# Kernel tuning notes

Measured on AMD Instinct MI355X. Metric: run time of the kernel, lower is better.

## Reference

```python
"""Interleaved hybrid backbone for a flow-matching generator over latent tokens.

Layer i uses token mixer (i mod 2): 0 -> multi-scale pooling mixer (PoolFormer style),
1 -> multi-head latent attention (DeepSeek-V3 style, low-rank q/kv, decoupled 2-D axial
rotary key). Every layer is followed by a dense SwiGLU FFN. Every sub-layer uses sandwich
RMSNorm with adaLN shift/scale/gate from SiLU(c) (latent) or SiLU(c_ctx) (context).
Context tokens are an un-noised prefix through the same weights: they read only context,
while latent tokens read context + latent.

Inputs:  x (BATCH, SEQ, D_MODEL), c (BATCH, D_MODEL), ctx (BATCH, CTX_LEN, D_MODEL),
         c_ctx (D_MODEL,), plus per-layer parameters.
Output:  latent stream (BATCH, SEQ, D_MODEL).
"""
import jax, jax.numpy as jnp
from jax import lax

D_MODEL = 2048
BATCH = 2
SEQ = 8192
DEPTH = 4

GRID_W = 64
CTX_LEN = 256
N_MIXERS = 2
N_POOL_LAYERS = (DEPTH + 1) // 2
N_MLA_LAYERS = DEPTH // 2
POOL_WINDOWS = (2, 4, 8, 16)
POOL_GROUPS = len(POOL_WINDOWS)
POOL_GW = D_MODEL // POOL_GROUPS
N_HEADS = 16
Q_LORA = 512
KV_LORA = 512
QK_NOPE = 128
ROPE_DIM = 64
AXIS_DIM = ROPE_DIM // 2
V_DIM = 128
QK_DIM = QK_NOPE + ROPE_DIM
ATTN_SCALE = QK_DIM ** -0.5
ROPE_BASE = 10000.0
Q_BLOCK = 128
D_FF = ((8 * D_MODEL // 3 + 255) // 256) * 256
RMS_EPS = 1e-6
N_MOD = 6


def rmsnorm(x, g):
    xf = x.astype(jnp.float32)
    xf = xf * lax.rsqrt(jnp.mean(xf * xf, axis=-1, keepdims=True) + RMS_EPS)
    return (xf * g.astype(jnp.float32)).astype(x.dtype)


def modulate(h, shift, scale):
    return h * (1.0 + scale) + shift


def swiglu(u, w1, w3, w2):
    return (jax.nn.silu(u @ w1) * (u @ w3)) @ w2


def axial_rope_tables(L):
    """cos/sin of shape (L, 2, AXIS_DIM//2): axis 0 = row angles, axis 1 = column angles."""
    rows = L // GRID_W
    row = jnp.repeat(jnp.arange(rows, dtype=jnp.float32), GRID_W)
    col = jnp.tile(jnp.arange(GRID_W, dtype=jnp.float32), rows)
    inv = ROPE_BASE ** (-jnp.arange(0, AXIS_DIM, 2, dtype=jnp.float32) / AXIS_DIM)
    ang = jnp.stack([row[:, None] * inv, col[:, None] * inv], axis=1)
    return jnp.cos(ang), jnp.sin(ang)


def apply_axial_rope(x, cos, sin):
    """x: (B, L, [H,] ROPE_DIM); first half of dims rotated by row, second by column."""
    extra = x.ndim - 3
    half = AXIS_DIM // 2
    xs = x.reshape(x.shape[:-1] + (2, 2, half))
    bshape = (cos.shape[0],) + (1,) * extra + (2, half)
    c = cos.reshape(bshape).astype(x.dtype)
    s = sin.reshape(bshape).astype(x.dtype)
    x1, x2 = xs[..., 0, :], xs[..., 1, :]
    out = jnp.stack([x1 * c - x2 * s, x2 * c + x1 * s], axis=-2)
    return out.reshape(x.shape)


def pool_mixer(u, w, scale):
    """Multi-scale centred mean pooling minus identity, per-group linear map, channel scale.
    u: (B, L, D); w: (G, GW, GW); scale: (D,)."""
    B, L, D = u.shape
    t = jnp.arange(L)
    uf = u.astype(jnp.float32)
    csum = jnp.concatenate([jnp.zeros((B, 1, D), jnp.float32), lax.cumsum(uf, axis=1)], axis=1)
    outs = []
    for g, win in enumerate(POOL_WINDOWS):
        lo = jnp.clip(t - win // 2, 0, L)
        hi = jnp.clip(t + win // 2, 0, L)
        cs_g = csum[..., g * POOL_GW:(g + 1) * POOL_GW]
        cnt = (hi - lo).astype(jnp.float32)[None, :, None]
        outs.append((cs_g[:, hi] - cs_g[:, lo]) / cnt - uf[..., g * POOL_GW:(g + 1) * POOL_GW])
    pooled = jnp.stack(outs, axis=2).astype(u.dtype)
    y = jnp.einsum('blgc,gcd->blgd', pooled, w).reshape(B, L, D)
    return y * scale


def mla_queries(u, w_dq, q_norm, w_uq):
    B, L, _ = u.shape
    q = (rmsnorm(u @ w_dq, q_norm) @ w_uq).reshape(B, L, N_HEADS, QK_DIM)
    return q[..., :QK_NOPE], q[..., QK_NOPE:]


def mla_keys_values(u, w_dkv, kv_norm, w_ukv):
    B, L, _ = u.shape
    ckv = u @ w_dkv
    c_kv, k_rope = ckv[..., :KV_LORA], ckv[..., KV_LORA:]
    kv = (rmsnorm(c_kv, kv_norm) @ w_ukv).reshape(B, L, N_HEADS, QK_NOPE + V_DIM)
    return kv[..., :QK_NOPE], k_rope, kv[..., QK_NOPE:]


def attend(q_nope, q_rope, k_nope, k_rope, v):
    """q_*: (B, Q, H, .); k_nope, v: (B, K, H, .); k_rope shared over heads: (B, K, ROPE_DIM)."""
    s = jnp.einsum('bqhd,bkhd->bhqk', q_nope, k_nope) + jnp.einsum('bqhr,bkr->bhqk', q_rope, k_rope)
    p = jax.nn.softmax(s.astype(jnp.float32) * ATTN_SCALE, axis=-1).astype(v.dtype)
    return jnp.einsum('bhqk,bkhd->bqhd', p, v)


def blocked_attention(q_nope, q_rope, k_nope, k_rope, v):
    """Dense bidirectional attention swept over 128-query blocks."""
    B, L = q_nope.shape[:2]
    nb = L // Q_BLOCK

    def blocks(a):
        return jnp.moveaxis(a.reshape((B, nb, Q_BLOCK) + a.shape[2:]), 1, 0)

    out = lax.map(lambda qs: attend(qs[0], qs[1], k_nope, k_rope, v), (blocks(q_nope), blocks(q_rope)))
    return jnp.moveaxis(out, 0, 1).reshape(B, L, N_HEADS * V_DIM)


def mla_mixer(u, uc, cos, sin, w_dqkv, q_norm, w_uq, kv_norm, w_ukv, w_o, ctx_out):
    w_dq, w_dkv = w_dqkv[:, :Q_LORA], w_dqkv[:, Q_LORA:]
    qn, qr = mla_queries(u, w_dq, q_norm, w_uq)
    kn, kr, v = mla_keys_values(u, w_dkv, kv_norm, w_ukv)
    qr = apply_axial_rope(qr, cos, sin)
    kr = apply_axial_rope(kr, cos, sin)
    kn_c, kr_c, v_c = mla_keys_values(uc, w_dkv, kv_norm, w_ukv)
    k_nope = jnp.concatenate([kn_c, kn], axis=1)
    k_rope = jnp.concatenate([kr_c, kr], axis=1)
    vv = jnp.concatenate([v_c, v], axis=1)
    y = blocked_attention(qn, qr, k_nope, k_rope, vv) @ w_o
    yc = None
    if ctx_out:
        B, C = uc.shape[:2]
        qn_c, qr_c = mla_queries(uc, w_dq, q_norm, w_uq)
        yc = attend(qn_c, qr_c, kn_c, kr_c, v_c).reshape(B, C, N_HEADS * V_DIM) @ w_o
    return y, yc


def setup_inputs(seed: int = 0) -> dict:
    key = jax.random.key(seed)
    ks = jax.random.split(key, 18)
    D = D_MODEL

    def nrm(k, shape, scale):
        return jax.random.normal(k, shape, jnp.float32) * scale

    return {
        "x": nrm(ks[0], (BATCH, SEQ, D), 1.0),
        "c": nrm(ks[1], (BATCH, D), 1.0),
        "ctx": nrm(ks[2], (BATCH, CTX_LEN, D), 1.0),
        "c_ctx": nrm(ks[3], (D,), 1.0),
        "ada_w": nrm(ks[4], (DEPTH, D, N_MOD * D), 0.5 * D ** -0.5),
        "ada_b": nrm(ks[5], (DEPTH, N_MOD * D), 0.01),
        "norm_g": 1.0 + nrm(ks[6], (DEPTH, 4, D), 0.05),
        "pool_w": nrm(ks[7], (N_POOL_LAYERS, POOL_GROUPS, POOL_GW, POOL_GW), POOL_GW ** -0.5),
        "pool_scale": 1.0 + nrm(ks[8], (N_POOL_LAYERS, D), 0.1),
        "mla_w_dqkv": nrm(ks[9], (N_MLA_LAYERS, D, Q_LORA + KV_LORA + ROPE_DIM), D ** -0.5),
        "mla_q_norm": 1.0 + nrm(ks[10], (N_MLA_LAYERS, Q_LORA), 0.05),
        "mla_w_uq": nrm(ks[11], (N_MLA_LAYERS, Q_LORA, N_HEADS * QK_DIM), Q_LORA ** -0.5),
        "mla_kv_norm": 1.0 + nrm(ks[12], (N_MLA_LAYERS, KV_LORA), 0.05),
        "mla_w_ukv": nrm(ks[13], (N_MLA_LAYERS, KV_LORA, N_HEADS * (QK_NOPE + V_DIM)), KV_LORA ** -0.5),
        "mla_w_o": nrm(ks[14], (N_MLA_LAYERS, N_HEADS * V_DIM, D), (N_HEADS * V_DIM) ** -0.5),
        "ffn_w1": nrm(ks[15], (DEPTH, D, D_FF), D ** -0.5),
        "ffn_w3": nrm(ks[16], (DEPTH, D, D_FF), D ** -0.5),
        "ffn_w2": nrm(ks[17], (DEPTH, D_FF, D), D_FF ** -0.5),
    }


def reference(x, c, ctx, c_ctx, ada_w, ada_b, norm_g, pool_w, pool_scale, mla_w_dqkv, mla_q_norm,
              mla_w_uq, mla_kv_norm, mla_w_ukv, mla_w_o, ffn_w1, ffn_w3, ffn_w2):
    L = x.shape[1]
    cos, sin = axial_rope_tables(L)
    s_lat = jax.nn.silu(c)[:, None, :]
    s_ctx = jax.nn.silu(c_ctx)[None, None, :]
    h, hc = x, ctx
    for i in range(DEPTH):
        ctx_out = i < DEPTH - 1
        use_pool = i % N_MIXERS == 0
        j = i // N_MIXERS
        mod = jnp.split(s_lat @ ada_w[i] + ada_b[i], N_MOD, axis=-1)
        mod_c = jnp.split(s_ctx @ ada_w[i] + ada_b[i], N_MOD, axis=-1)
        u = modulate(rmsnorm(h, norm_g[i, 0]), mod[0], mod[1])
        if use_pool:
            y = pool_mixer(u, pool_w[j], pool_scale[j])
            if ctx_out:
                uc = modulate(rmsnorm(hc, norm_g[i, 0]), mod_c[0], mod_c[1])
                yc = pool_mixer(uc, pool_w[j], pool_scale[j])
        else:
            uc = modulate(rmsnorm(hc, norm_g[i, 0]), mod_c[0], mod_c[1])
            y, yc = mla_mixer(u, uc, cos, sin, mla_w_dqkv[j], mla_q_norm[j], mla_w_uq[j],
                              mla_kv_norm[j], mla_w_ukv[j], mla_w_o[j], ctx_out)
        h = h + mod[2] * rmsnorm(y, norm_g[i, 1])
        u = modulate(rmsnorm(h, norm_g[i, 2]), mod[3], mod[4])
        h = h + mod[5] * rmsnorm(swiglu(u, ffn_w1[i], ffn_w3[i], ffn_w2[i]), norm_g[i, 3])
        if ctx_out:
            hc = hc + mod_c[2] * rmsnorm(yc, norm_g[i, 1])
            uc = modulate(rmsnorm(hc, norm_g[i, 2]), mod_c[3], mod_c[4])
            hc = hc + mod_c[5] * rmsnorm(swiglu(uc, ffn_w1[i], ffn_w3[i], ffn_w2[i]), norm_g[i, 3])
    return h
```

## Files before the change

kernel.hip:

```cpp
#include <hip/hip_runtime.h>
#include <cstdio>
#include <cstdint>

#ifndef MK_PER_PHASE
#define MK_PER_PHASE 0
#endif

#define LAS __attribute__((address_space(3)))
#define GAS __attribute__((address_space(1)))
typedef unsigned short bf16_t;
typedef short bf16x8 __attribute__((ext_vector_type(8)));
typedef short s16x4 __attribute__((ext_vector_type(4)));
typedef float f32x4 __attribute__((ext_vector_type(4)));
typedef float f32x2 __attribute__((ext_vector_type(2)));
typedef float f32x16 __attribute__((ext_vector_type(16)));
typedef unsigned u32x4 __attribute__((ext_vector_type(4)));
typedef unsigned u32x2 __attribute__((ext_vector_type(2)));

constexpr int D = 2048, SEQ = 8192, NB = 2, CTXL = 256, TL = NB * SEQ, TC = NB * CTXL, T = TL + TC;
constexpr int DFF = 5632, NH = 16, QKD = 192, NOPE = 128, ROPED = 64, VD = 128, QL = 512, KVL = 512;
constexpr int NDQKV = 1280;
constexpr int NQ = NH * QKD, NKV = NH * (NOPE + VD), NUP = NQ + NKV;
constexpr int NMOD = 6 * D;
constexpr float RMS_EPS = 1e-6f;
constexpr int NWAVES = 8, NTHREADS = 512;

__device__ __forceinline__ unsigned cvt_pk_bf16(float lo, float hi) { unsigned r; asm volatile("v_cvt_pk_bf16_f32 %0, %1, %2" : "=v"(r) : "v"(lo), "v"(hi)); return r; }
__device__ __forceinline__ float bf_lo(unsigned w) { return __uint_as_float(w << 16); }
__device__ __forceinline__ float bf_hi(unsigned w) { return __uint_as_float(w & 0xffff0000u); }
__device__ __forceinline__ float wave_sum(float v) {
#pragma unroll
    for (int o = 1; o < 64; o <<= 1) v += __shfl_xor(v, o);
    return v;
}

namespace pg8 {
constexpr int BM = 256, BK = 64, HALF = 128, HTB = HALF * BK * 2, STAGE_BYTES = 8 * HTB, NXCD = 8, WGM = 8;
__host__ __device__ __forceinline__ int lds_byte(int r, int c) { const int st = (r >> 4) * 2 + (c >> 5), rr = r & 15, cc = c & 31, ob = rr * 64 + cc * 2; return st * 1024 + (ob ^ (((ob >> 9) & 1) << 5)); }
__host__ __device__ __forceinline__ void stage_rc(int b, int& R, int& C) { const int st = b / 1024, sb = b % 1024, swz = sb ^ (((sb >> 9) & 1) << 5); R = (st >> 1) * 16 + swz / 64; C = (st & 1) * 32 + (swz % 64) / 2; }
__host__ __device__ __forceinline__ int perm32(int rho) { const int n = rho >> 4, i = rho & 15; return 8 * (i >> 2) + 4 * n + (i & 3); }

struct Unit { int pm, pn; };
struct Gemm { const bf16_t* A; const bf16_t* Bt; int M, N, K, lda, ldb; };

struct StaticOrder {
    int nM, nN, nwg, G, c;
    __host__ __device__ void init(int M, int N, int G_, int c_) { nM = M / BM; nN = N / BM; nwg = nM * nN; G = G_; c = c_; }
    __host__ __device__ bool next(int i, Unit& u) const {
        const long L = (long)i * G + c; if (L >= nwg) return false;
        int wgid = (int)L; { const int q = nwg / NXCD, r = nwg % NXCD, xcd = wgid % NXCD, off = wgid / NXCD; wgid = (xcd < r ? xcd * (q + 1) : r * (q + 1) + (xcd - r) * q) + off; }
        const int nig = WGM * nN, gid = wgid / nig, fm = gid * WGM, gsz = (nM - fm) < WGM ? (nM - fm) : WGM;
        u.pm = fm + ((wgid % nig) % gsz); u.pn = (wgid % nig) / gsz; return true;
    }
};

template <class Epi, class Sched, bool ALIGN_EPI = true>
__device__ __forceinline__ void gemm_phase(LAS unsigned char* lds, const Gemm g, const Sched& S, const Epi& E) {
    int tid = threadIdx.x; asm volatile("" : "+v"(tid));
    const int wid = __builtin_amdgcn_readfirstlane(tid >> 6), lane = tid & 63, wr = wid >> 2, wc = wid & 3, fr = lane & 15, fq = lane >> 4;
    const int K = g.K, nt = K / BK;
    unsigned voffA[2], voffB[2];
#pragma unroll
    for (int i = 0; i < 2; ++i) { int R, C; stage_rc(tid * 16 + i * 8192, R, C); const int Rb = (R & ~31) + perm32(R & 31);
        voffA[i] = (unsigned)(R * g.lda + C) * 2u; voffB[i] = (unsigned)(Rb * g.ldb + C) * 2u; }
    const size_t kstep = (size_t)(BK * 2);
    const size_t hstepA = (size_t)HALF * g.lda * 2, hstepB = (size_t)HALF * g.ldb * 2;
    const size_t tstepA = 2 * hstepA, tstepB = 2 * hstepB;
    const unsigned ldsw = (unsigned)wid * 1024u;
    const int aoff = lds_byte(wr * 64 + fr, fq * 8), boff = lds_byte(wc * 32 + fr, fq * 8);
#define PG8_SA(b, h) (((b) * 2 + (h)) * HTB)
#define PG8_SB(b, h) ((4 + (b) * 2 + (h)) * HTB)
#define PG8_STAGE(bufoff, gbase, voff) do { _Pragma("unroll") for (int _i = 0; _i < 2; ++_i) \
        __builtin_amdgcn_global_load_lds((const unsigned*)((const char*)(gbase) + (voff)[_i]), (LAS unsigned*)(lds + (bufoff) + ldsw + _i * 8192), 16, 0, 0); } while (0)
#define PG8_LDA(dst, b, h) do { _Pragma("unroll") for (int m = 0; m < 4; ++m) _Pragma("unroll") for (int k = 0; k < 2; ++k) dst[m][k] = *(const LAS bf16x8*)(lds + PG8_SA(b, h) + aoff + m * 2048 + k * 1024); } while (0)
#define PG8_LDB(dst, b, h) do { _Pragma("unroll") for (int n = 0; n < 2; ++n) _Pragma("unroll") for (int k = 0; k < 2; ++k) dst[n][k] = *(const LAS bf16x8*)(lds + PG8_SB(b, h) + boff + n * 2048 + k * 1024); } while (0)
#define PG8_MMA(ai, bj, At, Bt) do { __builtin_amdgcn_s_setprio(1); _Pragma("unroll") for (int m = 0; m < 4; ++m) _Pragma("unroll") for (int n = 0; n < 2; ++n) _Pragma("unroll") for (int k = 0; k < 2; ++k) \
        acc[ai][bj][m][n] = __builtin_amdgcn_mfma_f32_16x16x32_bf16(Bt[n][k], At[m][k], acc[ai][bj][m][n], 0, 0, 0); __builtin_amdgcn_s_setprio(0); } while (0)
#define PG8_WAIT_V(n) asm volatile("s_waitcnt vmcnt(" #n ")" ::: "memory")
#define PG8_WAIT_L(n) asm volatile("s_waitcnt lgkmcnt(" #n ")" ::: "memory")
#define PG8_BAR __builtin_amdgcn_s_barrier()
#define PG8_SCHED __builtin_amdgcn_sched_barrier(0)
    Unit cur, nxt; int ui = 0;
    if (!S.next(0, cur)) return;
    f32x4 acc[2][2][4][2];
#pragma unroll
    for (int a = 0; a < 2; ++a)
#pragma unroll
        for (int b = 0; b < 2; ++b)
#pragma unroll
            for (int m = 0; m < 4; ++m)
#pragma unroll
                for (int n = 0; n < 2; ++n) acc[a][b][m][n] = (f32x4){0.f, 0.f, 0.f, 0.f};
    bf16x8 At[4][2], B0[2][2], B1[2][2];
    const char* cA = (const char*)g.A + (size_t)cur.pm * tstepA + (size_t)E.a_off(cur.pn) * 2; const char* cB = (const char*)g.Bt + (size_t)cur.pn * tstepB;
    PG8_STAGE(PG8_SB(0, 0), cB, voffB); PG8_STAGE(PG8_SB(0, 1), cB + hstepB, voffB); PG8_STAGE(PG8_SA(0, 0), cA, voffA); PG8_STAGE(PG8_SA(0, 1), cA + hstepA, voffA);
    if (wr == 1) PG8_BAR;
    PG8_WAIT_V(2); PG8_BAR;
    PG8_STAGE(PG8_SB(1, 0), cB + kstep, voffB); PG8_STAGE(PG8_SA(1, 0), cA + kstep, voffA); PG8_STAGE(PG8_SB(1, 1), cB + hstepB + kstep, voffB);
    PG8_WAIT_V(6); PG8_BAR;
    for (;;) {
        const bool has_next = S.next(ui + 1, nxt);
        const char* nA = has_next ? (const char*)g.A + (size_t)nxt.pm * tstepA + (size_t)E.a_off(nxt.pn) * 2 : cA; const char* nB = has_next ? (const char*)g.Bt + (size_t)nxt.pn * tstepB : cB;
        for (int t = 0; t < nt; t += 2) {
            const bool last = (t == nt - 2);
            const char* a1 = cA + (size_t)(t + 1) * kstep;
            const char* a2 = last ? nA : cA + (size_t)(t + 2) * kstep; const char* b2 = last ? nB : cB + (size_t)(t + 2) * kstep;
            const char* a3 = a2 + kstep; const char* b3 = b2 + kstep;
            PG8_LDB(B0, 0, 0); PG8_LDB(B1, 0, 1); PG8_SCHED; PG8_LDA(At, 0, 0); PG8_STAGE(PG8_SA(1, 1), a1 + hstepA, voffA);
            PG8_WAIT_V(8); PG8_WAIT_L(0); PG8_BAR; PG8_MMA(0, 0, At, B0); PG8_MMA(0, 1, At, B1); PG8_BAR; PG8_SCHED;
            PG8_LDA(At, 0, 1); PG8_STAGE(PG8_SB(0, 0), b2, voffB); PG8_STAGE(PG8_SB(0, 1), b2 + hstepB, voffB); PG8_STAGE(PG8_SA(0, 0), a2, voffA);
            PG8_WAIT_V(8); PG8_WAIT_L(0); PG8_BAR; PG8_MMA(1, 0, At, B0); PG8_MMA(1, 1, At, B1); PG8_BAR; PG8_SCHED;
            PG8_LDB(B0, 1, 0); PG8_LDB(B1, 1, 1); PG8_SCHED; PG8_LDA(At, 1, 0); PG8_STAGE(PG8_SA(0, 1), a2 + hstepA, voffA);
            PG8_WAIT_V(8); PG8_WAIT_L(0); PG8_BAR; PG8_MMA(0, 0, At, B0); PG8_MMA(0, 1, At, B1); PG8_BAR; PG8_SCHED;
            PG8_LDA(At, 1, 1); PG8_STAGE(PG8_SB(1, 0), b3, voffB); PG8_STAGE(PG8_SB(1, 1), b3 + hstepB, voffB); PG8_STAGE(PG8_SA(1, 0), a3, voffA);
            PG8_WAIT_V(8); PG8_WAIT_L(0); PG8_BAR; PG8_MMA(1, 0, At, B0); PG8_MMA(1, 1, At, B1); PG8_BAR; PG8_SCHED;
        }
        if constexpr (ALIGN_EPI) { if (wr == 0) PG8_BAR; }
        E(acc, cur, wr, wc, fr, fq);
        if (!has_next) break;
#pragma unroll
        for (int a = 0; a < 2; ++a)
#pragma unroll
            for (int b = 0; b < 2; ++b)
#pragma unroll
                for (int m = 0; m < 4; ++m)
#pragma unroll
                    for (int n = 0; n < 2; ++n) acc[a][b][m][n] = (f32x4){0.f, 0.f, 0.f, 0.f};
        cur = nxt; cA = nA; cB = nB; ++ui;
        if constexpr (ALIGN_EPI) { if (wr == 1) PG8_BAR; }
    }
    PG8_WAIT_V(0);
    if constexpr (!ALIGN_EPI) { if (wr == 0) PG8_BAR; }
    PG8_BAR;
#undef PG8_SA
#undef PG8_SB
#undef PG8_STAGE
#undef PG8_LDA
#undef PG8_LDB
#undef PG8_MMA
#undef PG8_WAIT_V
#undef PG8_WAIT_L
#undef PG8_BAR
#undef PG8_SCHED
}

struct EpiStore {
    bf16_t* O; int ldc; float* ssq0; float* ssq1; int split0, split1; int a_grp_tiles, a_grp_off;
    __device__ __forceinline__ int a_off(int pn) const { return a_grp_tiles ? (pn / a_grp_tiles) * a_grp_off : 0; }
    __device__ __forceinline__ void operator()(const f32x4 (&acc)[2][2][4][2], const Unit& u, int wr, int wc, int fr, int fq) const {
        const int row0 = u.pm * BM + wr * 64 + fr, col0 = u.pn * BM + wc * 32 + 8 * fq;
        float* ssq = u.pn < split0 ? ssq0 : (u.pn < split1 ? ssq1 : nullptr);
#pragma unroll
        for (int ai = 0; ai < 2; ++ai)
#pragma unroll
            for (int m = 0; m < 4; ++m) { const int row = row0 + ai * HALF + m * 16; bf16_t* rowp = O + (size_t)row * ldc + col0; float s = 0.f;
#pragma unroll
                for (int bj = 0; bj < 2; ++bj) { const f32x4 v0 = acc[ai][bj][m][0], v1 = acc[ai][bj][m][1];
                    s += (v0[0] * v0[0] + v0[1] * v0[1]) + (v0[2] * v0[2] + v0[3] * v0[3]) + (v1[0] * v1[0] + v1[1] * v1[1]) + (v1[2] * v1[2] + v1[3] * v1[3]);
                    u32x4 w; w.x = cvt_pk_bf16(v0[0], v0[1]); w.y = cvt_pk_bf16(v0[2], v0[3]); w.z = cvt_pk_bf16(v1[0], v1[1]); w.w = cvt_pk_bf16(v1[2], v1[3]);
                    *(u32x4*)(rowp + bj * HALF) = w; }
                if (ssq) { s += __shfl_xor(s, 16); s += __shfl_xor(s, 32); if (fq == 0) unsafeAtomicAdd(ssq + row, s); } }
    }
};
struct EpiSwiGLU {
    bf16_t* O; int ldc;
    __device__ __forceinline__ int a_off(int) const { return 0; }
    __device__ __forceinline__ void operator()(const f32x4 (&acc)[2][2][4][2], const Unit& u, int wr, int wc, int fr, int fq) const {
        const int row0 = u.pm * BM + wr * 64 + fr, col0 = u.pn * HALF + wc * 32 + 8 * fq;
#pragma unroll
        for (int ai = 0; ai < 2; ++ai)
#pragma unroll
            for (int m = 0; m < 4; ++m) { const int row = row0 + ai * HALF + m * 16; float gv[8];
#pragma unroll
                for (int n = 0; n < 2; ++n)
#pragma unroll
                    for (int j = 0; j < 4; ++j) { const float a = acc[ai][0][m][n][j], b = acc[ai][1][m][n][j]; gv[n * 4 + j] = a * __builtin_amdgcn_rcpf(1.f + __expf(-a)) * b; }
                u32x4 w; w.x = cvt_pk_bf16(gv[0], gv[1]); w.y = cvt_pk_bf16(gv[2], gv[3]); w.z = cvt_pk_bf16(gv[4], gv[5]); w.w = cvt_pk_bf16(gv[6], gv[7]);
                *(u32x4*)(O + (size_t)row * ldc + col0) = w; }
    }
};
struct EpiUp {
    bf16_t* Q; bf16_t* KV; const float* ssq_q; const float* ssq_kv;
    __device__ __forceinline__ int a_off(int pn) const { return pn < NQ / BM ? 0 : QL; }
    __device__ __forceinline__ void operator()(const f32x4 (&acc)[2][2][4][2], const Unit& u, int wr, int wc, int fr, int fq) const {
        const bool isq = u.pn < NQ / BM; const int ldc = isq ? NQ : NKV; bf16_t* O = isq ? Q : KV; const float* ssq = isq ? ssq_q : ssq_kv;
        const int row0 = u.pm * BM + wr * 64 + fr, col0 = (isq ? u.pn : u.pn - NQ / BM) * BM + wc * 32 + 8 * fq;
#pragma unroll
        for (int ai = 0; ai < 2; ++ai)
#pragma unroll
            for (int m = 0; m < 4; ++m) { const int row = row0 + ai * HALF + m * 16; bf16_t* rowp = O + (size_t)row * ldc + col0;
                const float rs = __builtin_amdgcn_rsqf(ssq[row] * (1.f / 512.f) + RMS_EPS);
#pragma unroll
                for (int bj = 0; bj < 2; ++bj) { const f32x4 v0 = acc[ai][bj][m][0] * rs, v1 = acc[ai][bj][m][1] * rs;
                    u32x4 w; w.x = cvt_pk_bf16(v0[0], v0[1]); w.y = cvt_pk_bf16(v0[2], v0[3]); w.z = cvt_pk_bf16(v1[0], v1[1]); w.w = cvt_pk_bf16(v1[2], v1[3]);
                    *(u32x4*)(rowp + bj * HALF) = w; } }
    }
};
}
namespace att {
constexpr int QBLK = 32, KVBLK = 64;
constexpr float SCALE = 0.07216878364870322f;
constexpr float THR = 8.f;
#ifndef ATT_SDEPTH
#define ATT_SDEPTH 1
#endif
constexpr int SDEPTH = ATT_SDEPTH;
constexpr int SHM_V = KVBLK * VD * 2, SHM_K = KVBLK * QKD * 2;
constexpr int LDS_BYTES = 2 * SHM_V + 2 * SHM_K + NWAVES * 64 * 4;
#define KOFF(row, ch) ((row) * 384 + ((((ch) ^ (((row) >> 1) & 7))) << 4))
#define SBAR() __builtin_amdgcn_sched_barrier(0)
__device__ __forceinline__ int crow(int r, int hi) { return (r & 3) + 8 * (r >> 2) + 4 * hi; }

__device__ __forceinline__ void partialSM(f32x16& p0, f32x16& p1, float& m_reg, float& mn, float& alpha) {
    constexpr float C = SCALE * 1.4426950408889634f;
    float pmax = p0[0];
#pragma unroll
    for (int r = 1; r < 16; ++r) pmax = fmaxf(pmax, p0[r]);
#pragma unroll
    for (int r = 0; r < 16; ++r) pmax = fmaxf(pmax, p1[r]);
    { auto rr = __builtin_amdgcn_permlane32_swap(__float_as_uint(pmax), __float_as_uint(pmax), false, false);
      pmax = fmaxf(__uint_as_float(rr[0]), __uint_as_float(rr[1])); }
    if (__builtin_expect(__all(pmax - m_reg <= THR / SCALE), 1)) { mn = m_reg; alpha = 1.f; }
    else { mn = fmaxf(m_reg, pmax); alpha = __builtin_amdgcn_exp2f((m_reg - mn) * C); m_reg = mn; }
    const float mnC = -mn * C;
#pragma unroll
    for (int r = 0; r < 16; ++r) p0[r] = fmaf(p0[r], C, mnC);
#pragma unroll
    for (int r = 0; r < 16; ++r) p1[r] = fmaf(p1[r], C, mnC);
#pragma unroll
    for (int r = 0; r < 16; ++r) p0[r] = __builtin_amdgcn_exp2f(p0[r]);
}
__device__ __forceinline__ void finishSM(f32x16& p0, f32x16& p1, float alpha, float& l_reg, bf16x8& pa0, bf16x8& pa1, bf16x8& pa2, bf16x8& pa3) {
#pragma unroll
    for (int r = 0; r < 16; ++r) p1[r] = __builtin_amdgcn_exp2f(p1[r]);
    float ps = 0;
#pragma unroll
    for (int r = 0; r < 16; ++r) ps += p0[r];
#pragma unroll
    for (int r = 0; r < 16; ++r) ps += p1[r];
    { auto rr = __builtin_amdgcn_permlane32_swap(__float_as_uint(ps), __float_as_uint(ps), false, false);
      ps = __uint_as_float(rr[0]) + __uint_as_float(rr[1]); }
    l_reg = l_reg * alpha + ps;
#define PK4(P, BASE, OUT) do { unsigned a0 = cvt_pk_bf16(P[BASE + 0], P[BASE + 1]), a1 = cvt_pk_bf16(P[BASE + 2], P[BASE + 3]);   \
    unsigned b0 = cvt_pk_bf16(P[BASE + 4], P[BASE + 5]), b1 = cvt_pk_bf16(P[BASE + 6], P[BASE + 7]);                              \
    auto r0 = __builtin_amdgcn_permlane32_swap(a0, b0, false, false); auto r1 = __builtin_amdgcn_permlane32_swap(a1, b1, false, false); \
    u32x4 w = {r0[0], r1[0], r0[1], r1[1]}; OUT = *reinterpret_cast<bf16x8*>(&w); } while (0)
    PK4(p0, 0, pa0); PK4(p0, 8, pa1); PK4(p1, 0, pa2); PK4(p1, 8, pa3);
#undef PK4
}
__device__ __forceinline__ void qkt(f32x16& p0, f32x16& p1, const char* Ks, const bf16x8* qr, int r32, int hi) {
    p0 = f32x16{}; p1 = f32x16{};
    const int x = (r32 >> 1) & 7; int kb[4];
#pragma unroll
    for (int d = 0; d < 4; ++d) kb[d] = r32 * 384 + (((2 * d + hi) ^ x) << 4);
#pragma unroll
    for (int d0 = 0; d0 < 12; ++d0) { const int q = d0 >> 2, d = d0 & 3;
        const bf16x8 b0 = *reinterpret_cast<const bf16x8*>(Ks + kb[d] + q * 128);
        const bf16x8 b1 = *reinterpret_cast<const bf16x8*>(Ks + kb[d] + q * 128 + 32 * 384);
        p0 = __builtin_amdgcn_mfma_f32_32x32x16_bf16(b0, qr[d0], p0, 0, 0, 0);
        p1 = __builtin_amdgcn_mfma_f32_32x32x16_bf16(b1, qr[d0], p1, 0, 0, 0); }
}
__device__ __forceinline__ int v_st(int k, int c) { const int kk = (k & ~0xC) | ((k & 4) << 1) | ((k & 8) >> 1); return ((kk >> 3) * 4 + (c >> 5)) * 512 + ((kk & 7) * 32 + (c & 31)) * 2; }
__device__ __forceinline__ int v_rd_base(int lane) { return ((lane & 3) << 3) | (((lane >> 2) & 3) << 6) | (((lane >> 4) & 1) << 5) | (((lane >> 5) & 1) << 8); }
constexpr int v_rd_off(int d0, int ks, int half) { return d0 * 512 + ks * 4096 + half * 2048; }
template <int OFF> __device__ __forceinline__ s16x4 tr_read(int vb) {
    s16x4 r; asm volatile("ds_read_b64_tr_b16 %0, %1 offset:%2" : "=&v"(r) : "v"(vb), "i"(OFF) : "memory"); return r;
}
template <int D0> __device__ __forceinline__ void pv_one(f32x16& od, int vb, bf16x8 pa0, bf16x8 pa1, bf16x8 pa2, bf16x8 pa3) {
    const s16x4 l0 = tr_read<v_rd_off(D0, 0, 0)>(vb), h0 = tr_read<v_rd_off(D0, 0, 1)>(vb), l1 = tr_read<v_rd_off(D0, 1, 0)>(vb), h1 = tr_read<v_rd_off(D0, 1, 1)>(vb);
    const s16x4 l2 = tr_read<v_rd_off(D0, 2, 0)>(vb), h2 = tr_read<v_rd_off(D0, 2, 1)>(vb), l3 = tr_read<v_rd_off(D0, 3, 0)>(vb), h3 = tr_read<v_rd_off(D0, 3, 1)>(vb);
    asm volatile("s_waitcnt lgkmcnt(0)" ::: "memory"); SBAR();
#define PK(L, H) (bf16x8){L[0], L[1], L[2], L[3], H[0], H[1], H[2], H[3]}
    od = __builtin_amdgcn_mfma_f32_32x32x16_bf16(pa0, PK(l0, h0), od, 0, 0, 0);
    od = __builtin_amdgcn_mfma_f32_32x32x16_bf16(pa1, PK(l1, h1), od, 0, 0, 0);
    od = __builtin_amdgcn_mfma_f32_32x32x16_bf16(pa2, PK(l2, h2), od, 0, 0, 0);
    od = __builtin_amdgcn_mfma_f32_32x32x16_bf16(pa3, PK(l3, h3), od, 0, 0, 0);
#undef PK
}
__device__ __forceinline__ void pv_d0(f32x16* o, int vb, bf16x8 pa0, bf16x8 pa1, bf16x8 pa2, bf16x8 pa3) {
    pv_one<0>(o[0], vb, pa0, pa1, pa2, pa3); pv_one<1>(o[1], vb, pa0, pa1, pa2, pa3); pv_one<2>(o[2], vb, pa0, pa1, pa2, pa3); pv_one<3>(o[3], vb, pa0, pa1, pa2, pa3);
}
__device__ __forceinline__ void rope8(bf16x8& x1, bf16x8& x2, const float* tab) {
    u32x4 a = *reinterpret_cast<u32x4*>(&x1), b = *reinterpret_cast<u32x4*>(&x2), oa, ob;
#pragma unroll
    for (int w = 0; w < 4; ++w) {
        const f32x4 cs = *reinterpret_cast<const f32x4*>(tab + 4 * w);
        const float a0 = bf_lo(a[w]), a1 = bf_hi(a[w]), b0 = bf_lo(b[w]), b1 = bf_hi(b[w]);
        oa[w] = cvt_pk_bf16(a0 * cs[0] - b0 * cs[1], a1 * cs[2] - b1 * cs[3]);
        ob[w] = cvt_pk_bf16(b0 * cs[0] + a0 * cs[1], b1 * cs[2] + a1 * cs[3]);
    }
    x1 = *reinterpret_cast<bf16x8*>(&oa); x2 = *reinterpret_cast<bf16x8*>(&ob);
}

struct Unit { const bf16_t* Qb; const bf16_t* KVh; bf16_t* Ob; int kb_lat, nt_lat, kb_ctx, NT, qpos0; };

__device__ __forceinline__ void attn_unit(const Unit& U, const bf16_t* __restrict__ KR, const float* __restrict__ ropetab, char* lds) {
    int tid = threadIdx.x; asm volatile("" : "+v"(tid));
    const int wid = tid >> 6, lane = tid & 63, r32 = lane & 31, hi = lane >> 5;
    char* V_lds = lds; char* K_lds = lds + 2 * SHM_V;
    float* wsf = (float*)(lds + 2 * SHM_V + 2 * SHM_K) + wid * 64; float* li_l = wsf; float* al_l = wsf + 32;
    float m_reg = -1e30f, l_reg = 0; f32x16 o[4] = {}; bf16x8 qr[12];
    const bf16_t* Qw = U.Qb + (size_t)(wid * QBLK + r32) * NQ + hi * 8;
#pragma unroll
    for (int d0 = 0; d0 < 12; ++d0) qr[d0] = *reinterpret_cast<const bf16x8*>(Qw + d0 * 16);
    if (U.qpos0 >= 0) { const int t = U.qpos0 + wid * QBLK + r32, pr = t >> 6, pc = t & 63;
        rope8(qr[8], qr[9], ropetab + (pr * 16 + hi * 8) * 2); rope8(qr[10], qr[11], ropetab + (pc * 16 + hi * 8) * 2); }
    const int sr = tid >> 4, sc = (tid & 15) * 8, vst0 = v_st(sr, sc), vst1 = v_st(32 + sr, sc);
    const int rr = tid >> 3, rc = (tid & 7) * 8;
    const unsigned vo0 = (unsigned)(sr * NKV + sc) * 2u, vo1 = (unsigned)((32 + sr) * NKV + sc) * 2u, vo2 = (unsigned)(rr * ROPED + rc) * 2u;
    const int kst0 = KOFF(sr, tid & 15), kst1 = KOFF(32 + sr, tid & 15), kst2 = KOFF(rr, 16 + (tid & 7));
    const int vb0 = (int)(uintptr_t)V_lds + v_rd_base(lane);
    struct { bf16x8 vs0, vs1, ks0, ks1, ks2; } sr_[SDEPTH];
    const int nt_lat = U.nt_lat, kb_lat = U.kb_lat, kb_ctx = U.kb_ctx - 64 * nt_lat, NT = U.NT;
    const bf16_t* KVh = U.KVh;
#define KROW(j) (((j) < nt_lat ? kb_lat : kb_ctx) + 64 * (j))
#define SLOAD(i, k0) do { const char* _kv = (const char*)KVh + (size_t)(k0) * (NKV * 2); const char* _kr = (const char*)KR + (size_t)(k0) * (ROPED * 2); \
    sr_[i].vs0 = *reinterpret_cast<const bf16x8*>(_kv + vo0 + NOPE * 2); sr_[i].vs1 = *reinterpret_cast<const bf16x8*>(_kv + vo1 + NOPE * 2); \
    sr_[i].ks0 = *reinterpret_cast<const bf16x8*>(_kv + vo0); sr_[i].ks1 = *reinterpret_cast<const bf16x8*>(_kv + vo1); \
    sr_[i].ks2 = *reinterpret_cast<const bf16x8*>(_kr + vo2); } while (0)
#define SWRITE(b, i) do { *(bf16x8*)(V_lds + (b) * SHM_V + vst0) = sr_[i].vs0; *(bf16x8*)(V_lds + (b) * SHM_V + vst1) = sr_[i].vs1; \
    *(bf16x8*)(K_lds + (b) * SHM_K + kst0) = sr_[i].ks0; *(bf16x8*)(K_lds + (b) * SHM_K + kst1) = sr_[i].ks1; *(bf16x8*)(K_lds + (b) * SHM_K + kst2) = sr_[i].ks2; } while (0)
#define SWAIT() do { if constexpr (SDEPTH == 2) asm volatile("s_waitcnt vmcnt(5)" ::: "memory"); else asm volatile("s_waitcnt vmcnt(0)" ::: "memory"); } while (0)
#define RESC(a) do { if (__any((a) < 1.f)) { if (hi == 0) al_l[r32] = (a); asm volatile("s_waitcnt lgkmcnt(0)" ::: "memory"); \
    _Pragma("unroll") for (int d = 0; d < 4; ++d) _Pragma("unroll") for (int r = 0; r < 16; ++r) o[d][r] *= al_l[crow(r, hi)]; } } while (0)
    f32x16 pA0, pA1, pB0, pB1; float mnA, mnB, alA, alB; bf16x8 pa0, pa1, pa2, pa3;
    constexpr int SE = 0, SO = SDEPTH - 1;
    SLOAD(SE, KROW(0)); asm volatile("s_waitcnt vmcnt(0)" ::: "memory"); SWRITE(0, SE); __syncthreads();
    qkt(pA0, pA1, K_lds, qr, r32, hi); partialSM(pA0, pA1, m_reg, mnA, alA);
    SLOAD(SO, KROW(1)); if constexpr (SDEPTH == 2) { if (2 < NT) SLOAD(SE, KROW(2)); }
    SWAIT(); SWRITE(1, SO); __syncthreads();
    for (int j = 1; j + 1 < NT; j += 2) {
        SBAR(); qkt(pB0, pB1, K_lds + SHM_K, qr, r32, hi);
        finishSM(pA0, pA1, alA, l_reg, pa0, pa1, pa2, pa3); SBAR();
        SLOAD(SO, KROW(j + SDEPTH)); SBAR();
        pv_d0(o, vb0, pa0, pa1, pa2, pa3); partialSM(pB0, pB1, m_reg, mnB, alB);
        __syncthreads(); SWAIT(); SWRITE(0, SE);
        RESC(alB); __syncthreads();
        SBAR(); qkt(pA0, pA1, K_lds, qr, r32, hi);
        finishSM(pB0, pB1, alB, l_reg, pa0, pa1, pa2, pa3); SBAR();
        if (SDEPTH == 1 || j + 3 < NT) SLOAD(SE, KROW(j + 1 + SDEPTH)); SBAR();
        pv_d0(o, vb0 + SHM_V, pa0, pa1, pa2, pa3); partialSM(pA0, pA1, m_reg, mnA, alA);
        __syncthreads(); SWAIT(); SWRITE(1, SO);
        RESC(alA); __syncthreads();
    }
    SBAR(); qkt(pB0, pB1, K_lds + SHM_K, qr, r32, hi);
    finishSM(pA0, pA1, alA, l_reg, pa0, pa1, pa2, pa3); SBAR();
    pv_d0(o, vb0, pa0, pa1, pa2, pa3); partialSM(pB0, pB1, m_reg, mnB, alB);
    __syncthreads(); RESC(alB);
    finishSM(pB0, pB1, alB, l_reg, pa0, pa1, pa2, pa3); SBAR();
    pv_d0(o, vb0 + SHM_V, pa0, pa1, pa2, pa3);
    if (hi == 0) li_l[r32] = l_reg; asm volatile("s_waitcnt lgkmcnt(0)" ::: "memory");
    float rli[16];
#pragma unroll
    for (int r = 0; r < 16; ++r) rli[r] = __builtin_amdgcn_rcpf(li_l[crow(r, hi)]);
    bf16_t* Ow = U.Ob + (size_t)(wid * QBLK) * D;
#pragma unroll
    for (int r = 0; r < 16; ++r) { const int orow = crow(r, hi);
#pragma unroll
        for (int d0 = 0; d0 < 4; ++d0) Ow[(size_t)orow * D + d0 * 32 + r32] = (bf16_t)(cvt_pk_bf16(o[d0][r] * rli[r], 0.f) & 0xffffu); }
    __syncthreads();
#undef KROW
#undef SLOAD
#undef SWRITE
#undef SWAIT
#undef RESC
}
}
constexpr size_t MiB = 1u << 20;
constexpr size_t WS_CTL = 0;
constexpr size_t WS_MOD = 64 * 1024;
constexpr size_t WS_SSQ = 1 * MiB;
constexpr size_t CTL_ZERO_BYTES = 3 * MiB;
constexpr size_t WS_ROPE = 3 * MiB;
constexpr size_t WS_W13 = 4 * MiB;
constexpr size_t WS_W2 = 180 * MiB;
constexpr size_t WS_WPOOL = 268 * MiB;
constexpr size_t WS_WDQKV = 272 * MiB;
constexpr size_t WS_WUP = 282 * MiB;
constexpr size_t WS_WO = 296 * MiB;
constexpr size_t WS_H = 312 * MiB;
constexpr size_t WS_U = 444 * MiB;
constexpr size_t WS_Y = 510 * MiB;
constexpr size_t WS_P = 576 * MiB;
constexpr size_t WS_G = 642 * MiB;
constexpr size_t WS_CQKV = 824 * MiB;
constexpr size_t WS_Q = 866 * MiB;
constexpr size_t WS_KV = 965 * MiB;
constexpr size_t WS_KR = 1097 * MiB;
constexpr size_t WS_END = 1100 * MiB;
static_assert(WS_W13 + (size_t)4 * 11264 * 2048 * 2 <= WS_W2 && WS_W2 + (size_t)4 * 2048 * 5632 * 2 <= WS_WPOOL && WS_H + (size_t)T * D * 4 <= WS_U && WS_U + (size_t)T * D * 2 <= WS_Y, "ws map");
static_assert(WS_G + (size_t)T * DFF * 2 <= WS_CQKV && WS_CQKV + (size_t)T * NDQKV * 2 <= WS_Q && WS_Q + (size_t)T * NQ * 2 <= WS_KV && WS_KV + (size_t)T * NKV * 2 <= WS_KR && WS_KR + (size_t)T * ROPED * 2 <= WS_END, "ws map");
static_assert(WS_MOD + (size_t)4 * 3 * NMOD * 4 <= WS_SSQ && WS_SSQ + (size_t)16 * T * 4 <= CTL_ZERO_BYTES, "ctl map");
constexpr int CW_TMO = 0, CW_BAR = 4096;

constexpr int RING_BYTES = 131072, MISC_OFF = RING_BYTES, LDS_BYTES = 147456;
static_assert(att::LDS_BYTES <= RING_BYTES, "attention LDS");

#define XB_TMO      128
#define XB_XCNT(j)  (256  + 64 * (j))
#define XB_XSUB(j)  (1280 + 64 * (j))
#define XB_XGEN(j)  (2304 + 64 * (j))
#define XB_TOP      3328
#define XB_TOPGEN   3392
#define XCD_BAR_WORDS 3456
#define XB_SPIN_CAP (1u << 22)
__device__ __forceinline__ unsigned xb_ld(unsigned* p)              { return __hip_atomic_load(p, __ATOMIC_RELAXED, __HIP_MEMORY_SCOPE_AGENT); }
__device__ __forceinline__ unsigned xb_add(unsigned* p, unsigned v) { return __hip_atomic_fetch_add(p, v, __ATOMIC_RELAXED, __HIP_MEMORY_SCOPE_AGENT); }
__device__ __forceinline__ unsigned xb_xcc_id() { return (unsigned)__builtin_amdgcn_s_getreg((3 << 11) | 20) & 0xFu; }
#define XB_SPIN(cond, bar) do { unsigned _sp = 0; while (cond) { __builtin_amdgcn_s_sleep(1); \
    if ((++_sp & 255u) == 0u) { if (xb_ld(&(bar)[XB_TMO])) break; if (_sp > XB_SPIN_CAP) { atomicAdd(&(bar)[XB_TMO], 1u); break; } } } } while (0)
struct XcdBarrier { unsigned* bar; unsigned x; volatile LAS unsigned* st; };
__device__ __forceinline__ XcdBarrier xcd_barrier_post(unsigned* bar, volatile LAS unsigned* st) {
    XcdBarrier b; b.bar = bar; b.x = xb_xcc_id(); b.st = st;
    if (threadIdx.x == 0) (void)xb_add(&bar[XB_XCNT(b.x)], 1u);
    return b;
}
__device__ __forceinline__ void xcd_barrier_complete(unsigned* bar, unsigned x, unsigned& nloc, unsigned& nx) {
    const unsigned G = gridDim.x * gridDim.y * gridDim.z;
    unsigned sum, cnt, mine, sp = 0u;
    for (;;) {
        sum = 0u; cnt = 0u; mine = 0u;
#pragma unroll
        for (unsigned j = 0; j < 16; ++j) { const unsigned c = xb_ld(&bar[XB_XCNT(j)]); sum += c; cnt += (c > 0u) ? 1u : 0u; mine = (j == x) ? c : mine; }
        if (sum == G) break;
        __builtin_amdgcn_s_sleep(1);
        if ((++sp & 255u) == 0u) { if (xb_ld(&bar[XB_TMO])) break; if (sp > XB_SPIN_CAP) { atomicAdd(&bar[XB_TMO], 1u); break; } }
    }
    nloc = mine > 0u ? mine : 1u; nx = cnt > 0u ? cnt : 1u;
}
__device__ __forceinline__ void xcd_barrier(const XcdBarrier& b) {
    asm volatile("s_waitcnt vmcnt(0)" ::: "memory");
    __syncthreads();
    if (threadIdx.x == 0) {
        unsigned* bar = b.bar;
        __builtin_amdgcn_s_waitcnt(0);
        unsigned nloc = b.st[0], nx = b.st[1];
        if (nloc == 0u) { xcd_barrier_complete(bar, b.x, nloc, nx); b.st[0] = nloc; b.st[1] = nx; }
        const unsigned old = xb_add(&bar[XB_XSUB(b.x)], 1u);
        const unsigned gen = old / nloc;
        if (old + 1u == (gen + 1u) * nloc) {
            __builtin_amdgcn_fence(__ATOMIC_RELEASE, "agent");
            asm volatile("s_waitcnt vmcnt(0)" ::: "memory");
            const unsigned og = xb_add(&bar[XB_TOP], 1u);
            const unsigned tg = og / nx;
            if (og + 1u == (tg + 1u) * nx) xb_add(&bar[XB_TOPGEN], 1u);
            else XB_SPIN(xb_ld(&bar[XB_TOPGEN]) == tg, bar);
            __builtin_amdgcn_fence(__ATOMIC_ACQUIRE, "agent");
            xb_add(&bar[XB_XGEN(b.x)], 1u);
            asm volatile("s_waitcnt vmcnt(0)" ::: "memory");
        } else {
            XB_SPIN(xb_ld(&bar[XB_XGEN(b.x)]) == gen, bar);
            __builtin_amdgcn_fence(__ATOMIC_ACQUIRE, "agent");
            asm volatile("s_waitcnt vmcnt(0)" ::: "memory");
        }
    }
    __syncthreads();
}

#define LDS_WAIT() asm volatile("s_waitcnt lgkmcnt(0)" ::: "memory")
__device__ __forceinline__ void tr_item(const float* __restrict__ W, int ldw, int k0, int n0, bf16_t* __restrict__ WT, int ldt, int drow0, const float* __restrict__ ksc, const float* __restrict__ nsc, LAS float* scr, int lane) {
    const float ns = nsc ? nsc[n0 + (lane & 31)] : 1.f;
#pragma unroll 8
    for (int i = 0; i < 32; ++i) { const int kk = 2 * i + (lane >> 5); float v = W[(size_t)(k0 + kk) * ldw + n0 + (lane & 31)] * ns; if (ksc) v *= ksc[k0 + kk]; scr[kk * 33 + (lane & 31)] = v; }
    LDS_WAIT(); asm volatile("" ::: "memory");
    const int c = lane & 7;
#pragma unroll
    for (int j = 0; j < 4; ++j) { const int n = (lane >> 3) + 8 * j; const LAS float* s = scr + (8 * c) * 33 + n;
        u32x4 o; o.x = cvt_pk_bf16(s[0 * 33], s[1 * 33]); o.y = cvt_pk_bf16(s[2 * 33], s[3 * 33]); o.z = cvt_pk_bf16(s[4 * 33], s[5 * 33]); o.w = cvt_pk_bf16(s[6 * 33], s[7 * 33]);
        *(u32x4*)(WT + (size_t)(drow0 + n) * ldt + k0 + 8 * c) = o; }
    LDS_WAIT(); asm volatile("" ::: "memory");
}

struct In {
    const float *x, *c, *ctx, *c_ctx, *ada_w, *ada_b, *norm_g, *pool_w, *pool_scale, *w_dqkv, *q_norm, *w_uq, *kv_norm, *w_ukv, *w_o, *w1, *w3, *w2;
};

__device__ __forceinline__ void prologue(const In& I, unsigned char* ws, LAS unsigned char* lds, int gw, int ngw, int wave, int lane, int gtid, int ngt) {
    LAS float* scr = (LAS float*)(lds + wave * 16384);
    bf16_t* W13 = (bf16_t*)(ws + WS_W13); bf16_t* W2 = (bf16_t*)(ws + WS_W2); bf16_t* WPOOL = (bf16_t*)(ws + WS_WPOOL); bf16_t* WDQKV = (bf16_t*)(ws + WS_WDQKV);
    bf16_t* WUP = (bf16_t*)(ws + WS_WUP); bf16_t* WO = (bf16_t*)(ws + WS_WO);
    constexpr int I_F = (D / 64) * (DFF / 32);
    constexpr int I_P = (512 / 64) * (512 / 32);
    constexpr int I_DQ = (D / 64) * (1088 / 32);
    constexpr int I_UQ = (QL / 64) * (NQ / 32), I_UKV = (KVL / 64) * (NKV / 32);
    constexpr int I_O = (D / 64) * (D / 32);
    constexpr int N_FFN = 12 * I_F, N_POOL = 8 * I_P, N_DQ = 2 * I_DQ, N_UQ = 2 * I_UQ, N_UKV = 2 * I_UKV, N_O = 2 * I_O;
    constexpr int NITEMS = N_FFN + N_POOL + N_DQ + N_UQ + N_UKV + N_O;
    for (int it = gw; it < NITEMS; it += ngw) {
        int r = it;
        if (r < N_FFN) { const int l = r / (3 * I_F), q = r % (3 * I_F), which = q / I_F, item = q % I_F;
            if (which < 2) { const int nblk = DFF / 32, kb = item / nblk, nb = item % nblk, n0 = nb * 32;
                tr_item((which ? I.w3 : I.w1) + (size_t)l * D * DFF, DFF, kb * 64, n0, W13 + (size_t)l * 2 * DFF * D, D, 256 * (n0 >> 7) + 128 * which + (n0 & 127), nullptr, nullptr, scr, lane); }
            else { const int nblk = D / 32, kb = item / nblk, nb = item % nblk;
                tr_item(I.w2 + (size_t)l * DFF * D, D, kb * 64, nb * 32, W2 + (size_t)l * D * DFF, DFF, nb * 32, nullptr, nullptr, scr, lane); }
            continue; }
        r -= N_FFN;
        if (r < N_POOL) { const int jg = r / I_P, item = r % I_P, j = jg >> 2, g = jg & 3, nblk = 512 / 32, kb = item / nblk, nb = item % nblk;
            tr_item(I.pool_w + (size_t)jg * 512 * 512, 512, kb * 64, nb * 32, WPOOL + (size_t)j * D * 512, 512, g * 512 + nb * 32, nullptr, I.pool_scale + j * D + g * 512, scr, lane); continue; }
        r -= N_POOL;
        if (r < N_DQ) { const int j = r / I_DQ, item = r % I_DQ, nblk = 1088 / 32, kb = item / nblk, nb = item % nblk;
            tr_item(I.w_dqkv + (size_t)j * D * 1088, 1088, kb * 64, nb * 32, WDQKV + (size_t)j * NDQKV * D, D, nb * 32, nullptr, nullptr, scr, lane); continue; }
        r -= N_DQ;
        if (r < N_UQ) { const int j = r / I_UQ, item = r % I_UQ, nblk = NQ / 32, kb = item / nblk, nb = item % nblk;
            tr_item(I.w_uq + (size_t)j * QL * NQ, NQ, kb * 64, nb * 32, WUP + (size_t)j * NUP * 512, 512, nb * 32, I.q_norm + j * QL, nullptr, scr, lane); continue; }
        r -= N_UQ;
        if (r < N_UKV) { const int j = r / I_UKV, item = r % I_UKV, nblk = NKV / 32, kb = item / nblk, nb = item % nblk;
            tr_item(I.w_ukv + (size_t)j * KVL * NKV, NKV, kb * 64, nb * 32, WUP + (size_t)j * NUP * 512, 512, NQ + nb * 32, I.kv_norm + j * KVL, nullptr, scr, lane); continue; }
        r -= N_UKV;
        { const int j = r / I_O, item = r % I_O, nblk = D / 32, kb = item / nblk, nb = item % nblk;
            tr_item(I.w_o + (size_t)j * D * D, D, kb * 64, nb * 32, WO + (size_t)j * D * D, D, nb * 32, nullptr, nullptr, scr, lane); }
    }
    { constexpr int PER = (NDQKV - 1088) * D / 8;
        for (int i = gtid; i < 2 * PER; i += ngt) { const int j = i / PER, q = i % PER; *(u32x4*)(WDQKV + (size_t)j * NDQKV * D + (size_t)1088 * D + (size_t)q * 8) = (u32x4){0u, 0u, 0u, 0u}; } }
    if (gtid < 128 * 16) { const int pos = gtid >> 4, f = gtid & 15; const float inv = powf(10000.f, -(float)(2 * f) / 32.f), ang = (float)pos * inv;
        float* tab = (float*)(ws + WS_ROPE); tab[gtid * 2] = cosf(ang); tab[gtid * 2 + 1] = sinf(ang); }
    { float* MOD = (float*)(ws + WS_MOD); constexpr int NSTRIP = NMOD / 256, KSPL = 16, KLEN = D / KSPL;
        for (int task = gw; task < 4 * NSTRIP * KSPL; task += ngw) { const int ks = task % KSPL, st = (task / KSPL) % NSTRIP, l = task / (KSPL * NSTRIP), k0 = ks * KLEN;
            float sv[3][2];
#pragma unroll
            for (int h = 0; h < 2; ++h) { const int k = k0 + h * 64 + lane; const float c0 = I.c[k], c1 = I.c[D + k], c2 = I.c_ctx[k];
                sv[0][h] = c0 / (1.f + __expf(-c0)); sv[1][h] = c1 / (1.f + __expf(-c1)); sv[2][h] = c2 / (1.f + __expf(-c2)); }
            const float* wp = I.ada_w + ((size_t)l * D + k0) * NMOD + st * 256 + lane * 4;
            f32x4 a0 = {0.f, 0.f, 0.f, 0.f}, a1 = a0, a2 = a0;
#pragma unroll
            for (int h = 0; h < 2; ++h)
#pragma unroll 8
                for (int kk = 0; kk < 64; ++kk) { const f32x4 w = *(const f32x4*)(wp + (size_t)(h * 64 + kk) * NMOD);
                    a0 += w * __shfl(sv[0][h], kk); a1 += w * __shfl(sv[1][h], kk); a2 += w * __shfl(sv[2][h], kk); }
            if (ks == 0) { const f32x4 bv = *(const f32x4*)(I.ada_b + (size_t)l * NMOD + st * 256 + lane * 4); a0 += bv; a1 += bv; a2 += bv; }
            float* mp = MOD + (size_t)l * 3 * NMOD + st * 256 + lane * 4;
#pragma unroll
            for (int e = 0; e < 4; ++e) { unsafeAtomicAdd(mp + e, a0[e]); unsafeAtomicAdd(mp + NMOD + e, a1[e]); unsafeAtomicAdd(mp + 2 * NMOD + e, a2[e]); }
        } }
}

struct RN { const float* hin_lat; const float* hin_ctx; const bf16_t* Y; const float* ssq; const float* gate; const float* gY; float* hout_lat; float* hout_ctx;
            const float* gN; const float* shift; const float* scale; bf16_t* U; int nrows; };
template <bool HAS_Y, bool WRITE_U>
__device__ __forceinline__ void resid_norm(const RN& a, int gw, int ngw, int lane) {
    asm volatile("" : "+v"(lane));
    for (int gi = gw; gi < a.nrows / 4; gi += ngw) {
        const int r0 = gi * 4, s = r0 < SEQ ? 0 : (r0 < TL ? 1 : 2);
        f32x4 A[8], B[8], C[8];
#pragma unroll
        for (int j = 0; j < 8; ++j) { const int col = 4 * lane + 256 * j;
            if (HAS_Y) A[j] = *(const f32x4*)(a.gate + (size_t)s * NMOD + col) * *(const f32x4*)(a.gY + col);
            if (WRITE_U) { B[j] = *(const f32x4*)(a.gN + col) * (*(const f32x4*)(a.scale + (size_t)s * NMOD + col) + 1.f); C[j] = *(const f32x4*)(a.shift + (size_t)s * NMOD + col); } }
        for (int rr = 0; rr < 4; ++rr) { const int r = r0 + rr;
            const float* hp = r < TL ? a.hin_lat + (size_t)r * D : a.hin_ctx + (size_t)(r - TL) * D;
            float* op = r < TL ? (a.hout_lat ? a.hout_lat + (size_t)r * D : nullptr) : (a.hout_ctx ? a.hout_ctx + (size_t)(r - TL) * D : nullptr);
            f32x4 h[8];
#pragma unroll
            for (int j = 0; j < 8; ++j) h[j] = *(const f32x4*)(hp + 4 * lane + 256 * j);
            if (HAS_Y) { const float rs = __builtin_amdgcn_rsqf(a.ssq[r] * (1.f / D) + RMS_EPS);
#pragma unroll
                for (int j = 0; j < 8; ++j) { const u32x2 yw = *(const u32x2*)(a.Y + (size_t)r * D + 4 * lane + 256 * j);
                    const f32x4 y = {bf_lo(yw.x), bf_hi(yw.x), bf_lo(yw.y), bf_hi(yw.y)}; h[j] += A[j] * (y * rs); } }
            if (op) {
#pragma unroll
                for (int j = 0; j < 8; ++j) *(f32x4*)(op + 4 * lane + 256 * j) = h[j]; }
            if (WRITE_U) { float ss = 0.f;
#pragma unroll
                for (int j = 0; j < 8; ++j) ss += (h[j][0] * h[j][0] + h[j][1] * h[j][1]) + (h[j][2] * h[j][2] + h[j][3] * h[j][3]);
                const float rstd = __builtin_amdgcn_rsqf(wave_sum(ss) * (1.f / D) + RMS_EPS);
#pragma unroll
                for (int j = 0; j < 8; ++j) { const f32x4 u = (h[j] * rstd) * B[j] + C[j]; u32x2 w; w.x = cvt_pk_bf16(u[0], u[1]); w.y = cvt_pk_bf16(u[2], u[3]);
                    *(u32x2*)(a.U + (size_t)r * D + 4 * lane + 256 * j) = w; } }
        }
    }
}

__device__ __forceinline__ void pool_phase(const bf16_t* __restrict__ U, bf16_t* __restrict__ P, int bid, int nblk, int tid) {
    asm volatile("" : "+v"(tid));
    const int half = tid >> 8, c8 = tid & 255, w2 = 1 << (c8 >> 6);
    for (int it = bid * 2 + half; it < T / 8; it += 2 * nblk) {
        const int r0 = it * 8; int sbase, L;
        if (r0 < TL) { sbase = (r0 / SEQ) * SEQ; L = SEQ; } else { sbase = TL + ((r0 - TL) / CTXL) * CTXL; L = CTXL; }
        const bf16_t* Us = U + (size_t)sbase * D + c8 * 8;
        const int t0 = r0 - sbase;
        float S[8] = {0.f, 0.f, 0.f, 0.f, 0.f, 0.f, 0.f, 0.f};
#define ACC8(sign, row) do { const u32x4 _w = *(const u32x4*)(Us + (size_t)(row) * D); \
        S[0] += sign bf_lo(_w.x); S[1] += sign bf_hi(_w.x); S[2] += sign bf_lo(_w.y); S[3] += sign bf_hi(_w.y); S[4] += sign bf_lo(_w.z); S[5] += sign bf_hi(_w.z); S[6] += sign bf_lo(_w.w); S[7] += sign bf_hi(_w.w); } while (0)
        { const int lo = max(t0 - w2, 0), hi = min(t0 + w2, L); for (int j = lo; j < hi; ++j) ACC8(+, j); }
        for (int i = 0; i < 8; ++i) { const int t = t0 + i, lo = max(t - w2, 0), hi = min(t + w2, L); const float inv = 1.f / (float)(hi - lo);
            const u32x4 uw = *(const u32x4*)(Us + (size_t)t * D);
            u32x4 o; o.x = cvt_pk_bf16(S[0] * inv - bf_lo(uw.x), S[1] * inv - bf_hi(uw.x)); o.y = cvt_pk_bf16(S[2] * inv - bf_lo(uw.y), S[3] * inv - bf_hi(uw.y));
            o.z = cvt_pk_bf16(S[4] * inv - bf_lo(uw.z), S[5] * inv - bf_hi(uw.z)); o.w = cvt_pk_bf16(S[6] * inv - bf_lo(uw.w), S[7] * inv - bf_hi(uw.w));
            *(u32x4*)(P + (size_t)(sbase + t) * D + c8 * 8) = o;
            if (t + w2 < L) ACC8(+, t + w2);
            if (t - w2 >= 0) ACC8(-, t - w2); }
#undef ACC8
    }
}

__device__ __forceinline__ void krope_phase(const bf16_t* __restrict__ CQKV, bf16_t* __restrict__ KR, const float* __restrict__ tab, int gtid, int ngt) {
    asm volatile("" : "+v"(gtid));
    for (int i = gtid; i < T * 32; i += ngt) { const int r = i >> 5, ax = (i >> 4) & 1, f = i & 15;
        const bf16_t* src = CQKV + (size_t)r * NDQKV + 1024 + ax * 32 + f; const float x1 = bf_lo((unsigned)src[0]), x2 = bf_lo((unsigned)src[16]); float o1 = x1, o2 = x2;
        if (r < TL) { const int t = r & (SEQ - 1), pos = ax ? (t & 63) : (t >> 6); const float c = tab[(pos * 16 + f) * 2], s = tab[(pos * 16 + f) * 2 + 1]; o1 = x1 * c - x2 * s; o2 = x2 * c + x1 * s; }
        bf16_t* dst = KR + (size_t)r * ROPED + ax * 32 + f; dst[0] = (bf16_t)(cvt_pk_bf16(o1, 0.f) & 0xffffu); dst[16] = (bf16_t)(cvt_pk_bf16(o2, 0.f) & 0xffffu); }
}

#ifndef EN_P0
#define EN_P0 1
#endif
#ifndef EN_P1
#define EN_P1 1
#endif
#ifndef EN_S0
#define EN_S0 1
#endif
#ifndef EN_S1
#define EN_S1 1
#endif
#ifndef EN_S2
#define EN_S2 1
#endif
#ifndef EN_S3
#define EN_S3 1
#endif
#ifndef EN_S4
#define EN_S4 1
#endif
#ifndef EN_S5
#define EN_S5 1
#endif
#ifndef EN_S6
#define EN_S6 1
#endif
#ifndef EN_S7
#define EN_S7 1
#endif
struct Args { const float* in[18]; float* out; unsigned char* ws; int ph_lo, ph_hi; };
constexpr int N_PHASES = 34;

__global__ void __launch_bounds__(NTHREADS, 2) mk_fwd(Args args) {
    extern __shared__ __attribute__((aligned(16))) unsigned char lds_raw[];
    LAS unsigned char* lds = (LAS unsigned char*)lds_raw;
    volatile LAS unsigned* MISC = (volatile LAS unsigned*)(lds + MISC_OFF);
    const int G = gridDim.x, bid = blockIdx.x, ngw = G * NWAVES, ngt = G * NTHREADS;
    unsigned char* ws = args.ws;
    for (int u = threadIdx.x; u < (LDS_BYTES - MISC_OFF) / 4; u += NTHREADS) ((LAS unsigned*)(lds + MISC_OFF))[u] = 0u;
    __syncthreads();
    const int lo = args.ph_lo, hi = args.ph_hi;
    const bool use_bar = (hi - lo) > 1;
    XcdBarrier bar; bar.bar = (unsigned*)(ws + WS_CTL) + CW_BAR; bar.x = 0; bar.st = MISC + 8;
    if (use_bar) bar = xcd_barrier_post((unsigned*)(ws + WS_CTL) + CW_BAR, MISC + 8);
#define IN(k) (lo <= (k) && (k) < hi)
#define PHASE_END(k) do { if (hi > (k) + 1) xcd_barrier(bar); } while (0)
#define SITE() int tid = threadIdx.x; asm volatile("" : "+v"(tid)); const int lane = tid & 63, wave = __builtin_amdgcn_readfirstlane(tid >> 6), gw = bid * NWAVES + wave, gtid = bid * NTHREADS + tid; \
               (void)lane; (void)gw; (void)gtid; const __attribute__((address_space(4))) char* kp_ = (const __attribute__((address_space(4))) char*)__builtin_amdgcn_kernarg_segment_ptr(); asm volatile("" : "+s"(kp_)); \
               unsigned char* wsl = *(unsigned char* const __attribute__((address_space(4)))*)(kp_ + 19 * 8); asm volatile("" : "+s"(wsl))
#define KIN(k) (*(const float* const __attribute__((address_space(4)))*)(kp_ + (k) * 8))
#define KOUT() (*(float* const __attribute__((address_space(4)))*)(kp_ + 18 * 8))
#define WP(type, off) ((type*)(wsl + (off)))

    if (EN_P0 && IN(0)) { SITE();
        In I; I.x = KIN(0); I.c = KIN(1); I.ctx = KIN(2); I.c_ctx = KIN(3); I.ada_w = KIN(4); I.ada_b = KIN(5); I.norm_g = KIN(6); I.pool_w = KIN(7);
        I.pool_scale = KIN(8); I.w_dqkv = KIN(9); I.q_norm = KIN(10); I.w_uq = KIN(11); I.kv_norm = KIN(12); I.w_ukv = KIN(13); I.w_o = KIN(14); I.w1 = KIN(15); I.w3 = KIN(16); I.w2 = KIN(17);
        prologue(I, wsl, lds, gw, ngw, wave, lane, gtid, ngt); PHASE_END(0); }
    if (EN_P1 && IN(1)) { SITE(); const float* MOD = WP(const float, WS_MOD);
        RN a; a.hin_lat = KIN(0); a.hin_ctx = KIN(2); a.Y = nullptr; a.ssq = nullptr; a.gate = nullptr; a.gY = nullptr; a.hout_lat = nullptr; a.hout_ctx = nullptr;
        a.gN = KIN(6); a.shift = MOD; a.scale = MOD + D; a.U = WP(bf16_t, WS_U); a.nrows = T;
        resid_norm<false, true>(a, gw, ngw, lane); PHASE_END(1); }

    for (int L = 0; L < 4; ++L) {
        const int base = 2 + 8 * L, j = L >> 1; const bool pool = (L & 1) == 0;
        const int Mrows = (L == 3) ? TL : T;
        if (EN_S0 && IN(base + 0)) { SITE();
            if (pool) pool_phase(WP(const bf16_t, WS_U), WP(bf16_t, WS_P), bid, G, tid);
            else { float* SSQ = WP(float, WS_SSQ);
                pg8::Gemm g{WP(const bf16_t, WS_U), WP(const bf16_t, WS_WDQKV) + (size_t)j * NDQKV * D, T, NDQKV, D, D, D}; pg8::StaticOrder S; S.init(T, NDQKV, G, bid);
                pg8::EpiStore E{WP(bf16_t, WS_CQKV), NDQKV, SSQ + (size_t)(4 * L + 2) * T, SSQ + (size_t)(4 * L + 3) * T, 2, 4, 0, 0};
                pg8::gemm_phase<pg8::EpiStore, pg8::StaticOrder>(lds, g, S, E); }
            PHASE_END(base + 0); }
        if (EN_S1 && !pool && IN(base + 1)) { SITE(); float* SSQ = WP(float, WS_SSQ);
            krope_phase(WP(const bf16_t, WS_CQKV), WP(bf16_t, WS_KR), WP(const float, WS_ROPE), gtid, ngt);
            pg8::Gemm g{WP(const bf16_t, WS_CQKV), WP(const bf16_t, WS_WUP) + (size_t)j * NUP * 512, T, NUP, 512, NDQKV, 512}; pg8::StaticOrder S; S.init(T, NUP, G, bid);
            pg8::EpiUp E{WP(bf16_t, WS_Q), WP(bf16_t, WS_KV), SSQ + (size_t)(4 * L + 2) * T, SSQ + (size_t)(4 * L + 3) * T};
            pg8::gemm_phase<pg8::EpiUp, pg8::StaticOrder>(lds, g, S, E);
            PHASE_END(base + 1); }
        if (EN_S2 && !pool && IN(base + 2)) { SITE();
            const bf16_t* Qb = WP(const bf16_t, WS_Q); const bf16_t* KV = WP(const bf16_t, WS_KV); bf16_t* P = WP(bf16_t, WS_P);
            const int nlat = NB * NH * (SEQ / 256), nunits = nlat + (L == 1 ? NB * NH : 0);
            for (int u = bid; u < nunits; u += G) {
                att::Unit A;
                if (u < nlat) { const int pair = (u >> 8) * 8 + (u & 7), qb = (u & 255) >> 3, b = pair >> 4, h = pair & 15; const int row0 = b * SEQ + qb * 256;
                    A.Qb = Qb + (size_t)row0 * NQ + h * QKD; A.KVh = KV + h * 256; A.Ob = P + (size_t)row0 * D + h * VD; A.kb_lat = b * SEQ; A.nt_lat = SEQ / 64; A.kb_ctx = TL + b * CTXL; A.NT = SEQ / 64 + CTXL / 64; A.qpos0 = qb * 256; }
                else { const int v = u - nlat, b = v >> 4, h = v & 15; const int row0 = TL + b * CTXL;
                    A.Qb = Qb + (size_t)row0 * NQ + h * QKD; A.KVh = KV + h * 256; A.Ob = P + (size_t)row0 * D + h * VD; A.kb_lat = 0; A.nt_lat = 0; A.kb_ctx = row0; A.NT = CTXL / 64; A.qpos0 = -1; }
                att::attn_unit(A, WP(const bf16_t, WS_KR), WP(const float, WS_ROPE), (char*)lds_raw);
            }
            PHASE_END(base + 2); }
        if (EN_S3 && IN(base + 3)) { SITE(); float* ssq_mix = WP(float, WS_SSQ) + (size_t)(4 * L + 0) * T;
            pg8::Gemm g; pg8::EpiStore E{WP(bf16_t, WS_Y), D, ssq_mix, ssq_mix, 1 << 20, 1 << 20, 0, 0};
            if (pool) { g = pg8::Gemm{WP(const bf16_t, WS_P), WP(const bf16_t, WS_WPOOL) + (size_t)j * D * 512, Mrows, D, 512, D, 512}; E.a_grp_tiles = 2; E.a_grp_off = 512; }
            else g = pg8::Gemm{WP(const bf16_t, WS_P), WP(const bf16_t, WS_WO) + (size_t)j * D * D, Mrows, D, D, D, D};
            pg8::StaticOrder S; S.init(Mrows, D, G, bid);
            pg8::gemm_phase<pg8::EpiStore, pg8::StaticOrder>(lds, g, S, E);
            PHASE_END(base + 3); }
        if (EN_S4 && IN(base + 4)) { SITE(); const float* modL = WP(const float, WS_MOD) + (size_t)L * 3 * NMOD; const float* gL = KIN(6) + (size_t)L * 4 * D; float* H = WP(float, WS_H);
            RN a; a.hin_lat = L == 0 ? KIN(0) : H; a.hin_ctx = L == 0 ? KIN(2) : H + (size_t)TL * D; a.Y = WP(const bf16_t, WS_Y); a.ssq = WP(const float, WS_SSQ) + (size_t)(4 * L + 0) * T; a.gate = modL + 2 * D; a.gY = gL + D;
            a.hout_lat = H; a.hout_ctx = H + (size_t)TL * D; a.gN = gL + 2 * D; a.shift = modL + 3 * D; a.scale = modL + 4 * D; a.U = WP(bf16_t, WS_U); a.nrows = Mrows;
            resid_norm<true, true>(a, gw, ngw, lane); PHASE_END(base + 4); }
        if (EN_S5 && IN(base + 5)) { SITE(); pg8::Gemm g{WP(const bf16_t, WS_U), WP(const bf16_t, WS_W13) + (size_t)L * 2 * DFF * D, Mrows, 2 * DFF, D, D, D}; pg8::StaticOrder S; S.init(Mrows, 2 * DFF, G, bid);
            pg8::EpiSwiGLU E{WP(bf16_t, WS_G), DFF};
            pg8::gemm_phase<pg8::EpiSwiGLU, pg8::StaticOrder>(lds, g, S, E);
            PHASE_END(base + 5); }
        if (EN_S6 && IN(base + 6)) { SITE(); float* ssq_ffn = WP(float, WS_SSQ) + (size_t)(4 * L + 1) * T;
            pg8::Gemm g{WP(const bf16_t, WS_G), WP(const bf16_t, WS_W2) + (size_t)L * D * DFF, Mrows, D, DFF, DFF, DFF}; pg8::StaticOrder S; S.init(Mrows, D, G, bid);
            pg8::EpiStore E{WP(bf16_t, WS_Y), D, ssq_ffn, ssq_ffn, 1 << 20, 1 << 20, 0, 0};
            pg8::gemm_phase<pg8::EpiStore, pg8::StaticOrder>(lds, g, S, E);
            PHASE_END(base + 6); }
        if (EN_S7 && IN(base + 7)) { SITE(); const float* modL = WP(const float, WS_MOD) + (size_t)L * 3 * NMOD; const float* gL = KIN(6) + (size_t)L * 4 * D; float* H = WP(float, WS_H);
            RN a; a.hin_lat = H; a.hin_ctx = H + (size_t)TL * D; a.Y = WP(const bf16_t, WS_Y); a.ssq = WP(const float, WS_SSQ) + (size_t)(4 * L + 1) * T; a.gate = modL + 5 * D; a.gY = gL + 3 * D;
            if (L < 3) { a.hout_lat = H; a.hout_ctx = H + (size_t)TL * D; a.gN = gL + 4 * D; a.shift = modL + 3 * NMOD; a.scale = modL + 3 * NMOD + D; a.U = WP(bf16_t, WS_U); a.nrows = T;
                resid_norm<true, true>(a, gw, ngw, lane); }
            else { a.hout_lat = KOUT(); a.hout_ctx = nullptr; a.gN = nullptr; a.shift = nullptr; a.scale = nullptr; a.U = nullptr; a.nrows = TL;
                resid_norm<true, false>(a, gw, ngw, lane); }
            PHASE_END(base + 7); }
    }
#undef IN
#undef PHASE_END
}

extern "C" void kernel_launch(void* const* d_in, const int* in_sizes, int n_in, void* d_out, int out_size, void* d_ws, size_t ws_size, hipStream_t stream) {
    static int grid = 0;
    if (grid == 0) {
        if (n_in != 18 || in_sizes[0] != TL * D || out_size != TL * D || ws_size < WS_END) { fprintf(stderr, "kernel_launch: unexpected shapes (n_in %d, in0 %d, out %d, ws %zu); nothing launched\n", n_in, n_in > 0 ? in_sizes[0] : -1, out_size, ws_size); grid = -1; return; }
        int dev = 0, cus = 0, per_cu = 0;
        if (hipGetDevice(&dev) != hipSuccess || hipDeviceGetAttribute(&cus, hipDeviceAttributeMultiprocessorCount, dev) != hipSuccess) { grid = -1; return; }
        if (hipFuncSetAttribute((const void*)mk_fwd, hipFuncAttributeMaxDynamicSharedMemorySize, LDS_BYTES) != hipSuccess) { fprintf(stderr, "kernel_launch: hipFuncSetAttribute failed\n"); grid = -1; return; }
        if (hipOccupancyMaxActiveBlocksPerMultiprocessor(&per_cu, (const void*)mk_fwd, NTHREADS, LDS_BYTES) != hipSuccess || per_cu < 1) { fprintf(stderr, "kernel_launch: occupancy query says %d blocks per CU\n", per_cu); }
        (void)hipGetLastError();
        grid = cus;
    }
    if (grid < 0) return;
    if (hipMemsetAsync((char*)d_ws + WS_CTL, 0, CTL_ZERO_BYTES, stream) != hipSuccess) return;
    Args a{};
    for (int i = 0; i < 18; ++i) a.in[i] = (const float*)d_in[i];
    a.out = (float*)d_out; a.ws = (unsigned char*)d_ws;
#if MK_PER_PHASE
    for (int p = 0; p < N_PHASES; ++p) { const int k = p - 2, L = k >> 3, s = k & 7; if (p >= 2 && (L & 1) == 0 && (s == 1 || s == 2)) continue;
        a.ph_lo = p; a.ph_hi = p + 1; hipLaunchKernelGGL(mk_fwd, dim3(grid), dim3(NTHREADS), LDS_BYTES, stream, a); }
#else
    a.ph_lo = 0; a.ph_hi = N_PHASES; hipLaunchKernelGGL(mk_fwd, dim3(grid), dim3(NTHREADS), LDS_BYTES, stream, a);
#endif
    const hipError_t le = hipPeekAtLastError();
    if (le != hipSuccess) fprintf(stderr, "kernel_launch: launch failed: %s\n", hipGetErrorName(le));
}
```

Before: 8.921 ms.

## Split-K the context-row tail tiles of output GEMMs and pipeline resid_norm rows

Output-projection GEMMs (pool/Wo mixer output and FFN down-projection) now cover the latent rows with full-K tiles. The small context-row tail is split along K into several partial fp32 slabs, which are summed inside the residual-norm phase. This aims to fill idle workgroups during the ragged tail of each GEMM wave. resid_norm is rewritten to process one row per wave with double-buffered loads, modulation tables staged in LDS, and the output RMS recomputed from Y rather than taken from atomic ssq. The change adds a workspace region and extra fp32 traffic for partial sums, plus debug probe macros that are off by default.

```diff
diff --git a/kernel.hip b/kernel.hip
--- a/kernel.hip
+++ b/kernel.hip
@@ -6,6 +6,9 @@
 #define MK_PER_PHASE 0
 #endif
 
+#ifndef PROBE_DBL
+#define PROBE_DBL 0
+#endif
 #define LAS __attribute__((address_space(3)))
 #define GAS __attribute__((address_space(1)))
 typedef unsigned short bf16_t;
@@ -40,17 +43,27 @@
 __host__ __device__ __forceinline__ void stage_rc(int b, int& R, int& C) { const int st = b / 1024, sb = b % 1024, swz = sb ^ (((sb >> 9) & 1) << 5); R = (st >> 1) * 16 + swz / 64; C = (st & 1) * 32 + (swz % 64) / 2; }
 __host__ __device__ __forceinline__ int perm32(int rho) { const int n = rho >> 4, i = rho & 15; return 8 * (i >> 2) + 4 * n + (i & 3); }
 
-struct Unit { int pm, pn; };
+struct Unit { int pm, pn, kt0, nkt, part; };
 struct Gemm { const bf16_t* A; const bf16_t* Bt; int M, N, K, lda, ldb; };
 
 struct StaticOrder {
-    int nM, nN, nwg, G, c;
-    __host__ __device__ void init(int M, int N, int G_, int c_) { nM = M / BM; nN = N / BM; nwg = nM * nN; G = G_; c = c_; }
+    int nM, nN, nwg, G, c, nkt;
+    __host__ __device__ void init(int M, int N, int K, int G_, int c_) { nM = M / BM; nN = N / BM; nwg = nM * nN; G = G_; c = c_; nkt = K / BK; }
     __host__ __device__ bool next(int i, Unit& u) const {
         const long L = (long)i * G + c; if (L >= nwg) return false;
         int wgid = (int)L; { const int q = nwg / NXCD, r = nwg % NXCD, xcd = wgid % NXCD, off = wgid / NXCD; wgid = (xcd < r ? xcd * (q + 1) : r * (q + 1) + (xcd - r) * q) + off; }
         const int nig = WGM * nN, gid = wgid / nig, fm = gid * WGM, gsz = (nM - fm) < WGM ? (nM - fm) : WGM;
-        u.pm = fm + ((wgid % nig) % gsz); u.pn = (wgid % nig) / gsz; return true;
+        u.pm = fm + ((wgid % nig) % gsz); u.pn = (wgid % nig) / gsz; u.kt0 = 0; u.nkt = nkt; u.part = -1; return true;
+    }
+};
+struct HybridOrder {
+    StaticOrder full; int nfull, nsplit, S, nktp, nN, pm0, G, c;
+    __host__ __device__ void init(int Mfull, int Mtot, int N, int K, int G_, int c_, int S_) { full.init(Mfull, N, K, G_, c_); nfull = full.nwg; nN = N / BM; pm0 = Mfull / BM; S = S_; nktp = (K / BK) / S_;
+        nsplit = ((Mtot - Mfull) / BM) * nN * S_; G = G_; c = c_; }
+    __host__ __device__ bool next(int i, Unit& u) const {
+        const long L = (long)i * G + c; if (L < nfull) return full.next(i, u);
+        const int e = (int)(L - nfull); if (e >= nsplit) return false;
+        const int part = e % S, tile = e / S; u.pm = pm0 + tile / nN; u.pn = tile % nN; u.kt0 = part * nktp; u.nkt = nktp; u.part = part; return true;
     }
 };
 
@@ -58,7 +71,6 @@
 __device__ __forceinline__ void gemm_phase(LAS unsigned char* lds, const Gemm g, const Sched& S, const Epi& E) {
     int tid = threadIdx.x; asm volatile("" : "+v"(tid));
     const int wid = __builtin_amdgcn_readfirstlane(tid >> 6), lane = tid & 63, wr = wid >> 2, wc = wid & 3, fr = lane & 15, fq = lane >> 4;
-    const int K = g.K, nt = K / BK;
     unsigned voffA[2], voffB[2];
 #pragma unroll
     for (int i = 0; i < 2; ++i) { int R, C; stage_rc(tid * 16 + i * 8192, R, C); const int Rb = (R & ~31) + perm32(R & 31);
@@ -92,7 +104,7 @@
 #pragma unroll
                 for (int n = 0; n < 2; ++n) acc[a][b][m][n] = (f32x4){0.f, 0.f, 0.f, 0.f};
     bf16x8 At[4][2], B0[2][2], B1[2][2];
-    const char* cA = (const char*)g.A + (size_t)cur.pm * tstepA + (size_t)E.a_off(cur.pn) * 2; const char* cB = (const char*)g.Bt + (size_t)cur.pn * tstepB;
+    const char* cA = (const char*)g.A + (size_t)cur.pm * tstepA + (size_t)E.a_off(cur.pn) * 2 + (size_t)cur.kt0 * kstep; const char* cB = (const char*)g.Bt + (size_t)cur.pn * tstepB + (size_t)cur.kt0 * kstep;
     PG8_STAGE(PG8_SB(0, 0), cB, voffB); PG8_STAGE(PG8_SB(0, 1), cB + hstepB, voffB); PG8_STAGE(PG8_SA(0, 0), cA, voffA); PG8_STAGE(PG8_SA(0, 1), cA + hstepA, voffA);
     if (wr == 1) PG8_BAR;
     PG8_WAIT_V(2); PG8_BAR;
@@ -100,7 +112,8 @@
     PG8_WAIT_V(6); PG8_BAR;
     for (;;) {
         const bool has_next = S.next(ui + 1, nxt);
-        const char* nA = has_next ? (const char*)g.A + (size_t)nxt.pm * tstepA + (size_t)E.a_off(nxt.pn) * 2 : cA; const char* nB = has_next ? (const char*)g.Bt + (size_t)nxt.pn * tstepB : cB;
+        const char* nA = has_next ? (const char*)g.A + (size_t)nxt.pm * tstepA + (size_t)E.a_off(nxt.pn) * 2 + (size_t)nxt.kt0 * kstep : cA; const char* nB = has_next ? (const char*)g.Bt + (size_t)nxt.pn * tstepB + (size_t)nxt.kt0 * kstep : cB;
+        const int nt = cur.nkt;
         for (int t = 0; t < nt; t += 2) {
             const bool last = (t == nt - 2);
             const char* a1 = cA + (size_t)(t + 1) * kstep;
@@ -160,6 +173,30 @@
                     u32x4 w; w.x = cvt_pk_bf16(v0[0], v0[1]); w.y = cvt_pk_bf16(v0[2], v0[3]); w.z = cvt_pk_bf16(v1[0], v1[1]); w.w = cvt_pk_bf16(v1[2], v1[3]);
                     *(u32x4*)(rowp + bj * HALF) = w; }
                 if (ssq) { s += __shfl_xor(s, 16); s += __shfl_xor(s, 32); if (fq == 0) unsafeAtomicAdd(ssq + row, s); } }
+    }
+};
+struct EpiY {
+    bf16_t* O; float* Yp; int ldc, row_split, nsplit_rows; int a_grp_tiles, a_grp_off;
+    __device__ __forceinline__ int a_off(int pn) const { return a_grp_tiles ? (pn / a_grp_tiles) * a_grp_off : 0; }
+    __device__ __forceinline__ void operator()(const f32x4 (&acc)[2][2][4][2], const Unit& u, int wr, int wc, int fr, int fq) const {
+        const int row0 = u.pm * BM + wr * 64 + fr, col0 = u.pn * BM + wc * 32 + 8 * fq;
+        if (u.part < 0) {
+#pragma unroll
+            for (int ai = 0; ai < 2; ++ai)
+#pragma unroll
+                for (int m = 0; m < 4; ++m) { bf16_t* rowp = O + (size_t)(row0 + ai * HALF + m * 16) * ldc + col0;
+#pragma unroll
+                    for (int bj = 0; bj < 2; ++bj) { const f32x4 v0 = acc[ai][bj][m][0], v1 = acc[ai][bj][m][1];
+                        u32x4 w; w.x = cvt_pk_bf16(v0[0], v0[1]); w.y = cvt_pk_bf16(v0[2], v0[3]); w.z = cvt_pk_bf16(v1[0], v1[1]); w.w = cvt_pk_bf16(v1[2], v1[3]);
+                        *(u32x4*)(rowp + bj * HALF) = w; } }
+        } else { float* slab = Yp + (size_t)u.part * nsplit_rows * ldc;
+#pragma unroll
+            for (int ai = 0; ai < 2; ++ai)
+#pragma unroll
+                for (int m = 0; m < 4; ++m) { float* rowp = slab + (size_t)(row0 + ai * HALF + m * 16 - row_split) * ldc + col0;
+#pragma unroll
+                    for (int bj = 0; bj < 2; ++bj) { *(f32x4*)(rowp + bj * HALF) = acc[ai][bj][m][0]; *(f32x4*)(rowp + bj * HALF + 4) = acc[ai][bj][m][1]; } }
+        }
     }
 };
 struct EpiSwiGLU {
@@ -387,9 +424,10 @@
 constexpr size_t WS_Q = 866 * MiB;
 constexpr size_t WS_KV = 965 * MiB;
 constexpr size_t WS_KR = 1097 * MiB;
-constexpr size_t WS_END = 1100 * MiB;
+constexpr size_t WS_YP = 1100 * MiB;
+constexpr size_t WS_END = 1148 * MiB;
 static_assert(WS_W13 + (size_t)4 * 11264 * 2048 * 2 <= WS_W2 && WS_W2 + (size_t)4 * 2048 * 5632 * 2 <= WS_WPOOL && WS_H + (size_t)T * D * 4 <= WS_U && WS_U + (size_t)T * D * 2 <= WS_Y, "ws map");
-static_assert(WS_G + (size_t)T * DFF * 2 <= WS_CQKV && WS_CQKV + (size_t)T * NDQKV * 2 <= WS_Q && WS_Q + (size_t)T * NQ * 2 <= WS_KV && WS_KV + (size_t)T * NKV * 2 <= WS_KR && WS_KR + (size_t)T * ROPED * 2 <= WS_END, "ws map");
+static_assert(WS_G + (size_t)T * DFF * 2 <= WS_CQKV && WS_CQKV + (size_t)T * NDQKV * 2 <= WS_Q && WS_Q + (size_t)T * NQ * 2 <= WS_KV && WS_KV + (size_t)T * NKV * 2 <= WS_KR && WS_KR + (size_t)T * ROPED * 2 <= WS_YP && WS_YP + (size_t)11 * TC * D * 4 <= WS_END, "ws map");
 static_assert(WS_MOD + (size_t)4 * 3 * NMOD * 4 <= WS_SSQ && WS_SSQ + (size_t)16 * T * 4 <= CTL_ZERO_BYTES, "ctl map");
 constexpr int CW_TMO = 0, CW_BAR = 4096;
 
@@ -486,6 +524,9 @@
     constexpr int I_O = (D / 64) * (D / 32);
     constexpr int N_FFN = 12 * I_F, N_POOL = 8 * I_P, N_DQ = 2 * I_DQ, N_UQ = 2 * I_UQ, N_UKV = 2 * I_UKV, N_O = 2 * I_O;
     constexpr int NITEMS = N_FFN + N_POOL + N_DQ + N_UQ + N_UKV + N_O;
+#if PROBE_DBL == 1
+    for (int rep = 0; rep < 2; ++rep)
+#endif
     for (int it = gw; it < NITEMS; it += ngw) {
         int r = it;
         if (r < N_FFN) { const int l = r / (3 * I_F), q = r % (3 * I_F), which = q / I_F, item = q % I_F;
@@ -534,40 +575,54 @@
         } }
 }
 
-struct RN { const float* hin_lat; const float* hin_ctx; const bf16_t* Y; const float* ssq; const float* gate; const float* gY; float* hout_lat; float* hout_ctx;
+struct RN { const float* hin_lat; const float* hin_ctx; const bf16_t* Y; const float* Yp; int nparts; const float* gate; const float* gY; float* hout_lat; float* hout_ctx;
             const float* gN; const float* shift; const float* scale; bf16_t* U; int nrows; };
 template <bool HAS_Y, bool WRITE_U>
-__device__ __forceinline__ void resid_norm(const RN& a, int gw, int ngw, int lane) {
-    asm volatile("" : "+v"(lane));
-    for (int gi = gw; gi < a.nrows / 4; gi += ngw) {
-        const int r0 = gi * 4, s = r0 < SEQ ? 0 : (r0 < TL ? 1 : 2);
-        f32x4 A[8], B[8], C[8];
-#pragma unroll
-        for (int j = 0; j < 8; ++j) { const int col = 4 * lane + 256 * j;
-            if (HAS_Y) A[j] = *(const f32x4*)(a.gate + (size_t)s * NMOD + col) * *(const f32x4*)(a.gY + col);
-            if (WRITE_U) { B[j] = *(const f32x4*)(a.gN + col) * (*(const f32x4*)(a.scale + (size_t)s * NMOD + col) + 1.f); C[j] = *(const f32x4*)(a.shift + (size_t)s * NMOD + col); } }
-        for (int rr = 0; rr < 4; ++rr) { const int r = r0 + rr;
-            const float* hp = r < TL ? a.hin_lat + (size_t)r * D : a.hin_ctx + (size_t)(r - TL) * D;
-            float* op = r < TL ? (a.hout_lat ? a.hout_lat + (size_t)r * D : nullptr) : (a.hout_ctx ? a.hout_ctx + (size_t)(r - TL) * D : nullptr);
-            f32x4 h[8];
-#pragma unroll
-            for (int j = 0; j < 8; ++j) h[j] = *(const f32x4*)(hp + 4 * lane + 256 * j);
-            if (HAS_Y) { const float rs = __builtin_amdgcn_rsqf(a.ssq[r] * (1.f / D) + RMS_EPS);
-#pragma unroll
-                for (int j = 0; j < 8; ++j) { const u32x2 yw = *(const u32x2*)(a.Y + (size_t)r * D + 4 * lane + 256 * j);
-                    const f32x4 y = {bf_lo(yw.x), bf_hi(yw.x), bf_lo(yw.y), bf_hi(yw.y)}; h[j] += A[j] * (y * rs); } }
-            if (op) {
-#pragma unroll
-                for (int j = 0; j < 8; ++j) *(f32x4*)(op + 4 * lane + 256 * j) = h[j]; }
-            if (WRITE_U) { float ss = 0.f;
-#pragma unroll
-                for (int j = 0; j < 8; ++j) ss += (h[j][0] * h[j][0] + h[j][1] * h[j][1]) + (h[j][2] * h[j][2] + h[j][3] * h[j][3]);
-                const float rstd = __builtin_amdgcn_rsqf(wave_sum(ss) * (1.f / D) + RMS_EPS);
-#pragma unroll
-                for (int j = 0; j < 8; ++j) { const f32x4 u = (h[j] * rstd) * B[j] + C[j]; u32x2 w; w.x = cvt_pk_bf16(u[0], u[1]); w.y = cvt_pk_bf16(u[2], u[3]);
-                    *(u32x2*)(a.U + (size_t)r * D + 4 * lane + 256 * j) = w; } }
-        }
-    }
+__device__ __forceinline__ void resid_norm(const RN& a, LAS unsigned char* lds, int gw, int ngw, int tid) {
+    asm volatile("" : "+v"(tid)); const int lane = tid & 63;
+    typedef const GAS char* gcp; typedef GAS char* gp;
+    for (int i = tid; i < 3 * (D / 4); i += NTHREADS) { const int s = i / (D / 4), c4 = i % (D / 4); LAS f32x4* t = (LAS f32x4*)(lds + s * 24576) + c4;
+        if (HAS_Y) t[0] = *(const GAS f32x4*)((gcp)(a.gate + (size_t)s * NMOD) + 16 * c4) * *(const GAS f32x4*)((gcp)a.gY + 16 * c4);
+        if (WRITE_U) { t[D / 4] = *(const GAS f32x4*)((gcp)a.gN + 16 * c4) * (*(const GAS f32x4*)((gcp)(a.scale + (size_t)s * NMOD) + 16 * c4) + 1.f); t[2 * (D / 4)] = *(const GAS f32x4*)((gcp)(a.shift + (size_t)s * NMOD) + 16 * c4); } }
+    __syncthreads();
+    const unsigned l16 = (unsigned)lane * 16u, l8 = (unsigned)lane * 8u;
+    const int nrows = a.nrows, nparts = a.nparts;
+#define LDF4(base, j) (*(const GAS f32x4*)((gcp)(base) + l16 + 1024u * (j)))
+#define RN_LOAD(h, yw, r) do { const float* hp_ = (r) < TL ? a.hin_lat + (size_t)(r) * D : a.hin_ctx + (size_t)((r) - TL) * D; \
+        _Pragma("unroll") for (int j = 0; j < 8; ++j) h[j] = LDF4(hp_, j); \
+        if (HAS_Y && !((r) >= TL && nparts > 0)) { const bf16_t* yr_ = a.Y + (size_t)(r) * D; _Pragma("unroll") for (int j = 0; j < 8; ++j) yw[j] = *(const GAS u32x2*)((gcp)yr_ + l8 + 512u * j); } } while (0)
+#define RN_PROC(h, yw, r) do { const int s_ = (r) < SEQ ? 0 : ((r) < TL ? 1 : 2); const LAS f32x4* tb_ = (const LAS f32x4*)(lds + s_ * 24576) + lane; \
+        if (HAS_Y) { f32x4 y[8]; float sy = 0.f; \
+            if ((r) >= TL && nparts > 0) { _Pragma("unroll") for (int j = 0; j < 8; ++j) y[j] = (f32x4){0.f, 0.f, 0.f, 0.f}; \
+                for (int p = 0; p < nparts; ++p) { const float* yp_ = a.Yp + ((size_t)p * TC + ((r) - TL)) * D; _Pragma("unroll") for (int j = 0; j < 8; ++j) y[j] += LDF4(yp_, j); } } \
+            else { _Pragma("unroll") for (int j = 0; j < 8; ++j) y[j] = (f32x4){bf_lo(yw[j].x), bf_hi(yw[j].x), bf_lo(yw[j].y), bf_hi(yw[j].y)}; } \
+            _Pragma("unroll") for (int j = 0; j < 8; ++j) sy += (y[j][0] * y[j][0] + y[j][1] * y[j][1]) + (y[j][2] * y[j][2] + y[j][3] * y[j][3]); \
+            const float rs_ = __builtin_amdgcn_rsqf(wave_sum(sy) * (1.f / D) + RMS_EPS); \
+            _Pragma("unroll") for (int j = 0; j < 8; ++j) h[j] += tb_[64 * j] * (y[j] * rs_); } \
+        float* op_ = (r) < TL ? (a.hout_lat ? a.hout_lat + (size_t)(r) * D : nullptr) : (a.hout_ctx ? a.hout_ctx + (size_t)((r) - TL) * D : nullptr); \
+        if (op_) { _Pragma("unroll") for (int j = 0; j < 8; ++j) *(GAS f32x4*)((gp)op_ + l16 + 1024u * j) = h[j]; } \
+        if (WRITE_U) { float ss = 0.f; \
+            _Pragma("unroll") for (int j = 0; j < 8; ++j) ss += (h[j][0] * h[j][0] + h[j][1] * h[j][1]) + (h[j][2] * h[j][2] + h[j][3] * h[j][3]); \
+            const float rstd_ = __builtin_amdgcn_rsqf(wave_sum(ss) * (1.f / D) + RMS_EPS); bf16_t* ur_ = a.U + (size_t)(r) * D; \
+            _Pragma("unroll") for (int j = 0; j < 8; ++j) { const f32x4 u = (h[j] * rstd_) * tb_[D / 4 + 64 * j] + tb_[2 * (D / 4) + 64 * j]; u32x2 w; w.x = cvt_pk_bf16(u[0], u[1]); w.y = cvt_pk_bf16(u[2], u[3]); \
+                *(GAS u32x2*)((gp)ur_ + l8 + 512u * j) = w; } } } while (0)
+    f32x4 hA[8], hB[8]; u32x2 ywA[8], ywB[8];
+    int r = gw;
+    if (r < nrows) RN_LOAD(hA, ywA, r);
+    while (r < nrows) {
+        int rn = r + ngw;
+        if (rn < nrows) RN_LOAD(hB, ywB, rn);
+        RN_PROC(hA, ywA, r);
+        r = rn; if (r >= nrows) break;
+        rn = r + ngw;
+        if (rn < nrows) RN_LOAD(hA, ywA, rn);
+        RN_PROC(hB, ywB, r);
+        r = rn;
+    }
+#undef LDF4
+#undef RN_LOAD
+#undef RN_PROC
+    __syncthreads();
 }
 
 __device__ __forceinline__ void pool_phase(const bf16_t* __restrict__ U, bf16_t* __restrict__ P, int bid, int nblk, int tid) {
@@ -633,6 +688,7 @@
 #endif
 struct Args { const float* in[18]; float* out; unsigned char* ws; int ph_lo, ph_hi; };
 constexpr int N_PHASES = 34;
+constexpr int SPLIT_POOL = 2, SPLIT_WO = 8, SPLIT_FFN2 = 11;
 
 __global__ void __launch_bounds__(NTHREADS, 2) mk_fwd(Args args) {
     extern __shared__ __attribute__((aligned(16))) unsigned char lds_raw[];
@@ -660,9 +716,9 @@
         I.pool_scale = KIN(8); I.w_dqkv = KIN(9); I.q_norm = KIN(10); I.w_uq = KIN(11); I.kv_norm = KIN(12); I.w_ukv = KIN(13); I.w_o = KIN(14); I.w1 = KIN(15); I.w3 = KIN(16); I.w2 = KIN(17);
         prologue(I, wsl, lds, gw, ngw, wave, lane, gtid, ngt); PHASE_END(0); }
     if (EN_P1 && IN(1)) { SITE(); const float* MOD = WP(const float, WS_MOD);
-        RN a; a.hin_lat = KIN(0); a.hin_ctx = KIN(2); a.Y = nullptr; a.ssq = nullptr; a.gate = nullptr; a.gY = nullptr; a.hout_lat = nullptr; a.hout_ctx = nullptr;
+        RN a; a.hin_lat = KIN(0); a.hin_ctx = KIN(2); a.Y = nullptr; a.Yp = nullptr; a.nparts = 0; a.gate = nullptr; a.gY = nullptr; a.hout_lat = nullptr; a.hout_ctx = nullptr;
         a.gN = KIN(6); a.shift = MOD; a.scale = MOD + D; a.U = WP(bf16_t, WS_U); a.nrows = T;
-        resid_norm<false, true>(a, gw, ngw, lane); PHASE_END(1); }
+        resid_norm<false, true>(a, lds, gw, ngw, tid); PHASE_END(1); }
 
     for (int L = 0; L < 4; ++L) {
         const int base = 2 + 8 * L, j = L >> 1; const bool pool = (L & 1) == 0;
@@ -670,13 +726,13 @@
         if (EN_S0 && IN(base + 0)) { SITE();
             if (pool) pool_phase(WP(const bf16_t, WS_U), WP(bf16_t, WS_P), bid, G, tid);
             else { float* SSQ = WP(float, WS_SSQ);
-                pg8::Gemm g{WP(const bf16_t, WS_U), WP(const bf16_t, WS_WDQKV) + (size_t)j * NDQKV * D, T, NDQKV, D, D, D}; pg8::StaticOrder S; S.init(T, NDQKV, G, bid);
+                pg8::Gemm g{WP(const bf16_t, WS_U), WP(const bf16_t, WS_WDQKV) + (size_t)j * NDQKV * D, T, NDQKV, D, D, D}; pg8::StaticOrder S; S.init(T, NDQKV, D, G, bid);
                 pg8::EpiStore E{WP(bf16_t, WS_CQKV), NDQKV, SSQ + (size_t)(4 * L + 2) * T, SSQ + (size_t)(4 * L + 3) * T, 2, 4, 0, 0};
                 pg8::gemm_phase<pg8::EpiStore, pg8::StaticOrder>(lds, g, S, E); }
             PHASE_END(base + 0); }
         if (EN_S1 && !pool && IN(base + 1)) { SITE(); float* SSQ = WP(float, WS_SSQ);
             krope_phase(WP(const bf16_t, WS_CQKV), WP(bf16_t, WS_KR), WP(const float, WS_ROPE), gtid, ngt);
-            pg8::Gemm g{WP(const bf16_t, WS_CQKV), WP(const bf16_t, WS_WUP) + (size_t)j * NUP * 512, T, NUP, 512, NDQKV, 512}; pg8::StaticOrder S; S.init(T, NUP, G, bid);
+            pg8::Gemm g{WP(const bf16_t, WS_CQKV), WP(const bf16_t, WS_WUP) + (size_t)j * NUP * 512, T, NUP, 512, NDQKV, 512}; pg8::StaticOrder S; S.init(T, NUP, 512, G, bid);
             pg8::EpiUp E{WP(bf16_t, WS_Q), WP(bf16_t, WS_KV), SSQ + (size_t)(4 * L + 2) * T, SSQ + (size_t)(4 * L + 3) * T};
             pg8::gemm_phase<pg8::EpiUp, pg8::StaticOrder>(lds, g, S, E);
             PHASE_END(base + 1); }
@@ -692,32 +748,43 @@
                 att::attn_unit(A, WP(const bf16_t, WS_KR), WP(const float, WS_ROPE), (char*)lds_raw);
             }
             PHASE_END(base + 2); }
-        if (EN_S3 && IN(base + 3)) { SITE(); float* ssq_mix = WP(float, WS_SSQ) + (size_t)(4 * L + 0) * T;
-            pg8::Gemm g; pg8::EpiStore E{WP(bf16_t, WS_Y), D, ssq_mix, ssq_mix, 1 << 20, 1 << 20, 0, 0};
-            if (pool) { g = pg8::Gemm{WP(const bf16_t, WS_P), WP(const bf16_t, WS_WPOOL) + (size_t)j * D * 512, Mrows, D, 512, D, 512}; E.a_grp_tiles = 2; E.a_grp_off = 512; }
-            else g = pg8::Gemm{WP(const bf16_t, WS_P), WP(const bf16_t, WS_WO) + (size_t)j * D * D, Mrows, D, D, D, D};
-            pg8::StaticOrder S; S.init(Mrows, D, G, bid);
-            pg8::gemm_phase<pg8::EpiStore, pg8::StaticOrder>(lds, g, S, E);
+        if (EN_S3 && IN(base + 3)) { SITE();
+            pg8::Gemm g; pg8::EpiY E{WP(bf16_t, WS_Y), WP(float, WS_YP), D, TL, TC, 0, 0}; pg8::HybridOrder S;
+            if (pool) { g = pg8::Gemm{WP(const bf16_t, WS_P), WP(const bf16_t, WS_WPOOL) + (size_t)j * D * 512, Mrows, D, 512, D, 512}; E.a_grp_tiles = 2; E.a_grp_off = 512; S.init(TL, Mrows, D, 512, G, bid, SPLIT_POOL); }
+            else { g = pg8::Gemm{WP(const bf16_t, WS_P), WP(const bf16_t, WS_WO) + (size_t)j * D * D, Mrows, D, D, D, D}; S.init(TL, Mrows, D, D, G, bid, SPLIT_WO); }
+            pg8::gemm_phase<pg8::EpiY, pg8::HybridOrder>(lds, g, S, E);
             PHASE_END(base + 3); }
         if (EN_S4 && IN(base + 4)) { SITE(); const float* modL = WP(const float, WS_MOD) + (size_t)L * 3 * NMOD; const float* gL = KIN(6) + (size_t)L * 4 * D; float* H = WP(float, WS_H);
-            RN a; a.hin_lat = L == 0 ? KIN(0) : H; a.hin_ctx = L == 0 ? KIN(2) : H + (size_t)TL * D; a.Y = WP(const bf16_t, WS_Y); a.ssq = WP(const float, WS_SSQ) + (size_t)(4 * L + 0) * T; a.gate = modL + 2 * D; a.gY = gL + D;
+            RN a; a.hin_lat = L == 0 ? KIN(0) : H; a.hin_ctx = L == 0 ? KIN(2) : H + (size_t)TL * D; a.Y = WP(const bf16_t, WS_Y); a.Yp = WP(const float, WS_YP); a.nparts = Mrows > TL ? (pool ? SPLIT_POOL : SPLIT_WO) : 0; a.gate = modL + 2 * D; a.gY = gL + D;
             a.hout_lat = H; a.hout_ctx = H + (size_t)TL * D; a.gN = gL + 2 * D; a.shift = modL + 3 * D; a.scale = modL + 4 * D; a.U = WP(bf16_t, WS_U); a.nrows = Mrows;
-            resid_norm<true, true>(a, gw, ngw, lane); PHASE_END(base + 4); }
-        if (EN_S5 && IN(base + 5)) { SITE(); pg8::Gemm g{WP(const bf16_t, WS_U), WP(const bf16_t, WS_W13) + (size_t)L * 2 * DFF * D, Mrows, 2 * DFF, D, D, D}; pg8::StaticOrder S; S.init(Mrows, 2 * DFF, G, bid);
+#if PROBE_DBL == 4
+            { RN b = a; b.hout_lat = WP(float, WS_G); b.hout_ctx = WP(float, WS_G) + (size_t)TL * D; b.U = WP(bf16_t, WS_Q); resid_norm<true, true>(b, lds, gw, ngw, tid); }
+#endif
+            resid_norm<true, true>(a, lds, gw, ngw, tid); PHASE_END(base + 4); }
+        if (EN_S5 && IN(base + 5)) { SITE(); pg8::Gemm g{WP(const bf16_t, WS_U), WP(const bf16_t, WS_W13) + (size_t)L * 2 * DFF * D, Mrows, 2 * DFF, D, D, D}; pg8::StaticOrder S; S.init(Mrows, 2 * DFF, D, G, bid);
             pg8::EpiSwiGLU E{WP(bf16_t, WS_G), DFF};
             pg8::gemm_phase<pg8::EpiSwiGLU, pg8::StaticOrder>(lds, g, S, E);
+#if PROBE_DBL == 5
+            __syncthreads(); pg8::gemm_phase<pg8::EpiSwiGLU, pg8::StaticOrder>(lds, g, S, E);
+#endif
             PHASE_END(base + 5); }
-        if (EN_S6 && IN(base + 6)) { SITE(); float* ssq_ffn = WP(float, WS_SSQ) + (size_t)(4 * L + 1) * T;
-            pg8::Gemm g{WP(const bf16_t, WS_G), WP(const bf16_t, WS_W2) + (size_t)L * D * DFF, Mrows, D, DFF, DFF, DFF}; pg8::StaticOrder S; S.init(Mrows, D, G, bid);
-            pg8::EpiStore E{WP(bf16_t, WS_Y), D, ssq_ffn, ssq_ffn, 1 << 20, 1 << 20, 0, 0};
-            pg8::gemm_phase<pg8::EpiStore, pg8::StaticOrder>(lds, g, S, E);
+        if (EN_S6 && IN(base + 6)) { SITE();
+            pg8::Gemm g{WP(const bf16_t, WS_G), WP(const bf16_t, WS_W2) + (size_t)L * D * DFF, Mrows, D, DFF, DFF, DFF}; pg8::HybridOrder S; S.init(TL, Mrows, D, DFF, G, bid, SPLIT_FFN2);
+            pg8::EpiY E{WP(bf16_t, WS_Y), WP(float, WS_YP), D, TL, TC, 0, 0};
+            pg8::gemm_phase<pg8::EpiY, pg8::HybridOrder>(lds, g, S, E);
+#if PROBE_DBL == 6
+            __syncthreads(); pg8::gemm_phase<pg8::EpiY, pg8::HybridOrder>(lds, g, S, E);
+#endif
             PHASE_END(base + 6); }
         if (EN_S7 && IN(base + 7)) { SITE(); const float* modL = WP(const float, WS_MOD) + (size_t)L * 3 * NMOD; const float* gL = KIN(6) + (size_t)L * 4 * D; float* H = WP(float, WS_H);
-            RN a; a.hin_lat = H; a.hin_ctx = H + (size_t)TL * D; a.Y = WP(const bf16_t, WS_Y); a.ssq = WP(const float, WS_SSQ) + (size_t)(4 * L + 1) * T; a.gate = modL + 5 * D; a.gY = gL + 3 * D;
+            RN a; a.hin_lat = H; a.hin_ctx = H + (size_t)TL * D; a.Y = WP(const bf16_t, WS_Y); a.Yp = WP(const float, WS_YP); a.nparts = L < 3 ? SPLIT_FFN2 : 0; a.gate = modL + 5 * D; a.gY = gL + 3 * D;
             if (L < 3) { a.hout_lat = H; a.hout_ctx = H + (size_t)TL * D; a.gN = gL + 4 * D; a.shift = modL + 3 * NMOD; a.scale = modL + 3 * NMOD + D; a.U = WP(bf16_t, WS_U); a.nrows = T;
-                resid_norm<true, true>(a, gw, ngw, lane); }
+#if PROBE_DBL == 4
+                { RN b = a; b.hout_lat = WP(float, WS_G); b.hout_ctx = WP(float, WS_G) + (size_t)TL * D; b.U = WP(bf16_t, WS_Q); resid_norm<true, true>(b, lds, gw, ngw, tid); }
+#endif
+                resid_norm<true, true>(a, lds, gw, ngw, tid); }
             else { a.hout_lat = KOUT(); a.hout_ctx = nullptr; a.gN = nullptr; a.shift = nullptr; a.scale = nullptr; a.U = nullptr; a.nrows = TL;
-                resid_norm<true, false>(a, gw, ngw, lane); }
+                resid_norm<true, false>(a, lds, gw, ngw, tid); }
             PHASE_END(base + 7); }
     }
 #undef IN
```

Result: no change. 8.753 ms (-1.9%).
